# Kernel tuning notes

Measured on AMD Instinct MI355X. Metric: run time of the kernel, lower is better.

## Reference

```python
"""Hybrid diffusion / flow-matching backbone over a context-prefixed latent token stream.

DEPTH post-norm (DeepNorm) layers. Each layer:
  1) adaLN modulation (shift/scale/gate from SiLU(c) for latent tokens, SiLU(c_ctx) for context tokens)
  2) parallel token mixers on the same modulated input, fed by ONE combined input projection:
     A) bidirectional gated linear attention (GLA, chunked, low-rank data-dependent key decay)
     B) multi-head latent attention (low-rank q / kv compression, decoupled 2-D axial rotary key)
     C) bidirectional RWKV-7 time mixing (vector-valued state, data-dependent decay, in-context rate)
     each branch projected to D_MODEL, merged by per-channel sigmoid gates, then one output projection
  3) x <- LayerNorm(alpha * x + gate * mixer(x))
  4) adaLN-modulated squared-ReLU MLP, x <- LayerNorm(alpha * x + gate * mlp(x))
Context tokens share all weights, read only context tokens; latent tokens read context + latent.

Inputs: x (BATCH, SEQ, D_MODEL), c (BATCH, D_MODEL), ctx (BATCH, CTX_LEN, D_MODEL), c_ctx (D_MODEL,),
per-layer parameters stacked on a leading DEPTH axis.
Output: latent stream (BATCH, SEQ, D_MODEL).
"""
import jax, jax.numpy as jnp
from jax import lax
import numpy as np

D_MODEL = 1024
BATCH = 4
SEQ = 4096
DEPTH = 4

GRID_W = 64
CTX_LEN = 256
N_MOD = 6
GLA_HEADS = 4
GLA_DK = 64
GLA_DV = 128
GLA_GATE_RANK = 16
GLA_GATE_TEMP = 16.0
GLA_CHUNK = 64
MLA_HEADS = 8
MLA_Q_RANK = 384
MLA_KV_RANK = 256
MLA_NOPE = 64
MLA_ROPE = 32
MLA_DV = 64
MLA_SCALE = (MLA_NOPE + MLA_ROPE) ** -0.5
ATTN_BLOCK = 128
ROPE_BASE = 10000.0
RWKV_HEADS = 8
RWKV_HEAD = 64
RWKV_DECAY_RANK = 64
RWKV_AAA_RANK = 64
RWKV_GATE_RANK = 128
RWKV_GN_EPS = 64e-5
BRANCH_W = 512
N_BRANCH = 3
D_FF = 4 * D_MODEL
GLA_COLS = 2 * GLA_HEADS * GLA_DK + 2 * GLA_HEADS * GLA_DV + 2 * GLA_GATE_RANK
MLA_COLS = MLA_Q_RANK + MLA_KV_RANK + MLA_ROPE
RWKV_COLS = 3 * RWKV_HEADS * RWKV_HEAD + 2 * RWKV_DECAY_RANK + 2 * RWKV_AAA_RANK + RWKV_GATE_RANK
GATE_COLS = N_BRANCH * D_MODEL
N_IN = GLA_COLS + MLA_COLS + RWKV_COLS + GATE_COLS


def _split(z, sizes):
    idx = [int(i) for i in np.cumsum(sizes)[:-1]]
    return jnp.split(z, idx, axis=-1)


def _to_heads(a, n_heads):
    a = a.reshape(a.shape[:-1] + (n_heads, a.shape[-1] // n_heads))
    return jnp.swapaxes(a, -2, -3)


def _from_heads(a):
    a = jnp.swapaxes(a, -2, -3)
    return a.reshape(a.shape[:-2] + (-1,))


def _normalize(x, eps=1e-5):
    xf = x.astype(jnp.float32)
    mu = jnp.mean(xf, axis=-1, keepdims=True)
    var = jnp.mean(jnp.square(xf - mu), axis=-1, keepdims=True)
    return (xf - mu) * lax.rsqrt(var + eps)


def layer_norm(x, g, b):
    return (_normalize(x) * g + b).astype(x.dtype)


def modulate(x, shift, scale):
    return (_normalize(x, 1e-6) * (1.0 + scale) + shift).astype(x.dtype)


def rms_norm(x, g, eps=1e-6):
    xf = x.astype(jnp.float32)
    return (xf * lax.rsqrt(jnp.mean(xf * xf, axis=-1, keepdims=True) + eps) * g).astype(x.dtype)


def _stack_dirs(a, axis):
    return jnp.stack([a, jnp.flip(a, axis)])


def _flip_second(a2, axis):
    return jnp.stack([a2[0], jnp.flip(a2[1], axis)])


def _merge_dirs(y2, axis):
    return y2[0] + jnp.flip(y2[1], axis)


def _axial_rope(rows):
    n_axis = MLA_ROPE // 4
    inv = ROPE_BASE ** (-jnp.arange(n_axis, dtype=jnp.float32) / n_axis)
    row = jnp.repeat(jnp.arange(rows, dtype=jnp.float32), GRID_W)
    col = jnp.tile(jnp.arange(GRID_W, dtype=jnp.float32), rows)
    ang = jnp.concatenate([row[:, None] * inv, col[:, None] * inv], axis=-1)
    return jnp.cos(ang), jnp.sin(ang)


def _rope(x, cos, sin):
    x1, x2 = jnp.split(x, 2, axis=-1)
    return jnp.concatenate([x1 * cos - x2 * sin, x1 * sin + x2 * cos], axis=-1).astype(x.dtype)


def _gla_scan(q, k, v, logg, s0):
    """q, k, logg: (2, B, H, T, dk); v: (2, B, H, T, dv); s0: (2, B, H, dk, dv)."""
    T = q.shape[-2]
    n = T // GLA_CHUNK

    def chunk(a):
        return a.astype(jnp.float32).reshape(a.shape[:-2] + (n, GLA_CHUNK, a.shape[-1]))

    qc, kc, vc = chunk(q), chunk(k), chunk(v)
    b = jnp.cumsum(chunk(logg), axis=-2)
    b_last = b[..., -1:, :]
    q_in = qc * jnp.exp(b)
    k_in = kc * jnp.exp(-b)
    k_st = kc * jnp.exp(b_last - b)
    mask = jnp.tril(jnp.ones((GLA_CHUNK, GLA_CHUNK), dtype=bool))
    att = jnp.where(mask, jnp.einsum("...cd,...sd->...cs", q_in, k_in), 0.0)
    o_intra = jnp.einsum("...cs,...sv->...cv", att, vc)
    u = jnp.einsum("...cd,...cv->...dv", k_st, vc)
    decay = jnp.exp(b_last[..., 0, :])

    def step(s, xs):
        d, u_n = xs
        return d[..., None] * s + u_n, s

    s_fin, s_prev = lax.scan(step, s0, (jnp.moveaxis(decay, -2, 0), jnp.moveaxis(u, -3, 0)))
    o_inter = jnp.einsum("...cd,...dv->...cv", q_in, jnp.moveaxis(s_prev, 0, -3))
    o = (o_intra + o_inter).reshape(v.shape)
    return o.astype(v.dtype), s_fin


def _gla_prep(z, gk_up, gk_b):
    hk, hv, r = GLA_HEADS * GLA_DK, GLA_HEADS * GLA_DV, GLA_GATE_RANK
    q, k, v, gd_f, gd_b, og = _split(z, [hk, hk, hv, r, r, hv])
    gd = jnp.stack([gd_f, gd_b])
    logg = jax.nn.log_sigmoid((jnp.einsum("gbtr,grk->gbtk", gd, gk_up) + gk_b[:, None, None, :]).astype(jnp.float32)) / GLA_GATE_TEMP
    q = _to_heads(q, GLA_HEADS) * GLA_DK ** -0.5
    return (_stack_dirs(q, -2), _stack_dirs(_to_heads(k, GLA_HEADS), -2),
            _stack_dirs(_to_heads(v, GLA_HEADS), -2), _flip_second(_to_heads(logg, GLA_HEADS), -2), og)


def gla_branch(z, zc, gk_up, gk_b, norm_g, need_ctx):
    qc, kc, vc, gc, ogc = _gla_prep(zc, gk_up, gk_b)
    s0 = jnp.zeros((2, zc.shape[0], GLA_HEADS, GLA_DK, GLA_DV), jnp.float32)
    oc, s_ctx = _gla_scan(qc, kc, vc, gc, s0)
    q, k, v, g, og = _gla_prep(z, gk_up, gk_b)
    o, _ = _gla_scan(q, k, v, g, s_ctx)

    def post(o2, gate):
        o_h = rms_norm(_merge_dirs(o2, -2), norm_g)
        return (_from_heads(o_h) * jax.nn.silu(gate)).astype(z.dtype)

    return post(o, og), (post(oc, ogc) if need_ctx else None)


def _mla_proj(z, q_norm_g, kv_norm_g, w_uq, w_ukv):
    B, T, _ = z.shape
    qd, kvd, kr = _split(z, [MLA_Q_RANK, MLA_KV_RANK, MLA_ROPE])
    q = (rms_norm(qd, q_norm_g) @ w_uq).reshape(B, T, MLA_HEADS, MLA_NOPE + MLA_ROPE)
    kv = (rms_norm(kvd, kv_norm_g) @ w_ukv).reshape(B, T, MLA_HEADS, MLA_NOPE + MLA_DV)
    return q[..., :MLA_NOPE], q[..., MLA_NOPE:], kv[..., :MLA_NOPE], kr, kv[..., MLA_NOPE:]


def _mla_keys(k_nope, k_rope):
    B, T, H, _ = k_nope.shape
    return jnp.concatenate([k_nope, jnp.broadcast_to(k_rope[:, :, None, :], (B, T, H, MLA_ROPE))], axis=-1)


def _attend(q, k, v):
    s = jnp.einsum("bqhd,bkhd->bhqk", q, k).astype(jnp.float32) * MLA_SCALE
    p = jax.nn.softmax(s, axis=-1).astype(v.dtype)
    return jnp.einsum("bhqk,bkhv->bqhv", p, v)


def mla_branch(z, zc, q_norm_g, kv_norm_g, w_uq, w_ukv, cos, sin, need_ctx):
    B, T, _ = z.shape
    qn_c, qr_c, kn_c, kr_c, v_c = _mla_proj(zc, q_norm_g, kv_norm_g, w_uq, w_ukv)
    k_c = _mla_keys(kn_c, kr_c)
    qn, qr, kn, kr, v = _mla_proj(z, q_norm_g, kv_norm_g, w_uq, w_ukv)
    q = jnp.concatenate([qn, _rope(qr, cos[:, None, :], sin[:, None, :])], axis=-1)
    k = _mla_keys(kn, _rope(kr, cos, sin))
    k_all = jnp.concatenate([k_c, k], axis=1)
    v_all = jnp.concatenate([v_c, v], axis=1)
    nb = T // ATTN_BLOCK
    q_blocks = jnp.swapaxes(q.reshape(B, nb, ATTN_BLOCK, MLA_HEADS, MLA_NOPE + MLA_ROPE), 0, 1)
    o = lax.map(lambda qb: _attend(qb, k_all, v_all), q_blocks)
    y = jnp.swapaxes(o, 0, 1).reshape(B, T, MLA_HEADS * MLA_DV)
    yc = None
    if need_ctx:
        q_c = jnp.concatenate([qn_c, qr_c], axis=-1)
        yc = _attend(q_c, k_c, v_c).reshape(B, zc.shape[1], MLA_HEADS * MLA_DV)
    return y, yc


def _token_shift(z, mu):
    prev = jnp.pad(z[:, :-1], ((0, 0), (1, 0), (0, 0)))
    nxt = jnp.pad(z[:, 1:], ((0, 0), (0, 1), (0, 0)))
    return z + mu[0] * (prev - z) + mu[1] * (nxt - z)


def _rh(a):
    return a.reshape(a.shape[:-1] + (RWKV_HEADS, RWKV_HEAD))


def _rwkv_prep(z, shift_mu, w0, w_up, a0, a_up, g_up, k_k, k_a):
    W = RWKV_HEADS * RWKV_HEAD
    zs = _token_shift(z, shift_mu)
    r, k, v, wd_f, wd_b, ad_f, ad_b, gd = _split(
        zs, [W, W, W, RWKV_DECAY_RANK, RWKV_DECAY_RANK, RWKV_AAA_RANK, RWKV_AAA_RANK, RWKV_GATE_RANK])
    wd = jnp.stack([wd_f, wd_b])
    ad = jnp.stack([ad_f, ad_b])
    w_raw = (w0[:, None, None, :] + jnp.einsum("gbtr,grc->gbtc", jnp.tanh(wd), w_up)).astype(jnp.float32)
    decay = jnp.exp(-jnp.exp(-jax.nn.softplus(-w_raw) - 0.5))
    a = jax.nn.sigmoid(a0[:, None, None, :] + jnp.einsum("gbtr,grc->gbtc", ad, a_up))
    g = jax.nn.sigmoid(gd) @ g_up
    kk = _rh(k * k_k)
    kk = kk * lax.rsqrt(jnp.sum(kk * kk, axis=-1, keepdims=True) + 1e-12)
    k_eff = k * (1.0 + (a - 1.0) * k_a)
    return _rh(r), _rh(decay), _rh(k_eff), _rh(v), kk, _rh(a), g


def _rwkv_scan(r, w, k, v, kk, b, s0):
    """All inputs (2, B, T, H, N); state s0 (2, B, H, N_v, N_k)."""
    xs = tuple(jnp.moveaxis(a.astype(jnp.float32), 2, 0) for a in (r, w, k, v, kk, b))

    def step(s, xt):
        r_t, w_t, k_t, v_t, kk_t, b_t = xt
        sa = -jnp.einsum("...vk,...k->...v", s, kk_t)
        s = s * w_t[..., None, :] + sa[..., :, None] * b_t[..., None, :] + v_t[..., :, None] * k_t[..., None, :]
        return s, jnp.einsum("...vk,...k->...v", s, r_t)

    s_fin, y = lax.scan(step, s0, xs)
    return jnp.moveaxis(y, 0, 2), s_fin


def rwkv_branch(z, zc, shift_mu, w0, w_up, a0, a_up, g_up, k_k, k_a, r_k, ln_g, ln_b, need_ctx):
    r_k_h = r_k.reshape(RWKV_HEADS, RWKV_HEAD)

    def run(zz, s0):
        r, w, k_eff, v, kk, a, g = _rwkv_prep(zz, shift_mu, w0, w_up, a0, a_up, g_up, k_k, k_a)
        y2, s_fin = _rwkv_scan(_stack_dirs(r, 1), _flip_second(w, 1), _flip_second(k_eff, 1),
                               _stack_dirs(v, 1), _stack_dirs(kk, 1), _flip_second(kk[None] * a, 1), s0)
        return y2, s_fin, (r, k_eff, v, g)

    def post(y2, r, k_eff, v, g):
        B, T = y2.shape[1], y2.shape[2]
        y = _merge_dirs(y2, 1)
        mu = jnp.mean(y, axis=-1, keepdims=True)
        var = jnp.mean(jnp.square(y - mu), axis=-1, keepdims=True)
        yn = ((y - mu) * lax.rsqrt(var + RWKV_GN_EPS)).reshape(B, T, -1) * ln_g + ln_b
        bonus = jnp.sum(jnp.sum(r[None] * k_eff * r_k_h, axis=-1, keepdims=True) * v[None], axis=0)
        return ((yn + bonus.reshape(B, T, -1)) * g).astype(z.dtype)

    s0 = jnp.zeros((2, zc.shape[0], RWKV_HEADS, RWKV_HEAD, RWKV_HEAD), jnp.float32)
    y2c, s_ctx, aux_c = run(zc, s0)
    y2, _, aux = run(z, s_ctx)
    return post(y2, *aux), (post(y2c, *aux_c) if need_ctx else None)


def _merge(ya, yb, yr, zg, w_branch, w_out):
    u = jnp.einsum("btnw,nwd->btnd", jnp.stack([ya, yb, yr], axis=2), w_branch)
    gates = jax.nn.sigmoid(zg.reshape(zg.shape[:-1] + (N_BRANCH, D_MODEL)))
    return jnp.sum(gates * u, axis=2) @ w_out


def _mlp(h, w1, w2):
    return jnp.square(jax.nn.relu(h @ w1)) @ w2


def setup_inputs(seed: int = 0) -> dict:
    key = jax.random.key(seed)
    ks = iter(jax.random.split(key, 40))

    def nrm(shape, scale=1.0):
        return scale * jax.random.normal(next(ks), shape, jnp.float32)

    def unif(shape, lo, hi):
        return jax.random.uniform(next(ks), shape, jnp.float32, lo, hi)

    D, L, W = D_MODEL, DEPTH, BRANCH_W
    beta = (8.0 * DEPTH) ** -0.25
    hk = GLA_HEADS * GLA_DK
    return {
        "x": nrm((BATCH, SEQ, D)),
        "c": nrm((BATCH, D)),
        "ctx": nrm((BATCH, CTX_LEN, D)),
        "c_ctx": nrm((D,)),
        "ada_w": nrm((L, D, N_MOD * D), 0.5 * D ** -0.5),
        "ada_b": nrm((L, N_MOD * D), 0.02),
        "w_in": nrm((L, D, N_IN), D ** -0.5),
        "gla_gk_up": nrm((L, 2, GLA_GATE_RANK, hk), GLA_GATE_RANK ** -0.5),
        "gla_gk_b": nrm((L, 2, hk), 0.5),
        "gla_norm_g": 1.0 + nrm((L, GLA_DV), 0.05),
        "mla_q_norm_g": 1.0 + nrm((L, MLA_Q_RANK), 0.05),
        "mla_kv_norm_g": 1.0 + nrm((L, MLA_KV_RANK), 0.05),
        "mla_w_uq": nrm((L, MLA_Q_RANK, MLA_HEADS * (MLA_NOPE + MLA_ROPE)), MLA_Q_RANK ** -0.5),
        "mla_w_ukv": nrm((L, MLA_KV_RANK, MLA_HEADS * (MLA_NOPE + MLA_DV)), MLA_KV_RANK ** -0.5),
        "rwkv_shift_mu": unif((L, 2, RWKV_COLS), 0.0, 0.5),
        "rwkv_w0": unif((L, 2, W), -4.0, 0.0),
        "rwkv_w_up": nrm((L, 2, RWKV_DECAY_RANK, W), 0.5 * RWKV_DECAY_RANK ** -0.5),
        "rwkv_a0": nrm((L, 2, W), 0.1),
        "rwkv_a_up": nrm((L, 2, RWKV_AAA_RANK, W), 0.5 * RWKV_AAA_RANK ** -0.5),
        "rwkv_g_up": nrm((L, RWKV_GATE_RANK, W), RWKV_GATE_RANK ** -0.5),
        "rwkv_k_k": 0.85 + nrm((L, W), 0.05),
        "rwkv_k_a": 1.0 + nrm((L, W), 0.05),
        "rwkv_r_k": nrm((L, W), 0.1),
        "rwkv_ln_g": 1.0 + nrm((L, W), 0.05),
        "rwkv_ln_b": nrm((L, W), 0.02),
        "w_branch": nrm((L, N_BRANCH, W, D), W ** -0.5),
        "w_out": nrm((L, D, D), beta * D ** -0.5),
        "ln1_g": 1.0 + nrm((L, D), 0.05),
        "ln1_b": nrm((L, D), 0.02),
        "mlp_w1": nrm((L, D, D_FF), D ** -0.5),
        "mlp_w2": nrm((L, D_FF, D), beta * D_FF ** -0.5),
        "ln2_g": 1.0 + nrm((L, D), 0.05),
        "ln2_b": nrm((L, D), 0.02),
    }


def reference(x, c, ctx, c_ctx, ada_w, ada_b, w_in, gla_gk_up, gla_gk_b, gla_norm_g,
              mla_q_norm_g, mla_kv_norm_g, mla_w_uq, mla_w_ukv, rwkv_shift_mu, rwkv_w0, rwkv_w_up,
              rwkv_a0, rwkv_a_up, rwkv_g_up, rwkv_k_k, rwkv_k_a, rwkv_r_k, rwkv_ln_g, rwkv_ln_b,
              w_branch, w_out, ln1_g, ln1_b, mlp_w1, mlp_w2, ln2_g, ln2_b):
    B, T, D = x.shape
    rows = T // GRID_W
    cos, sin = _axial_rope(rows)
    alpha = (2.0 * DEPTH) ** 0.25
    col_sizes = [GLA_COLS, MLA_COLS, RWKV_COLS, GATE_COLS]
    xc = ctx
    for l in range(DEPTH):
        need_ctx = l < DEPTH - 1
        mod = (jax.nn.silu(c) @ ada_w[l] + ada_b[l]).reshape(B, N_MOD, 1, D)
        modc = (jax.nn.silu(c_ctx) @ ada_w[l] + ada_b[l]).reshape(N_MOD, 1, D)
        z = modulate(x, mod[:, 0], mod[:, 1]) @ w_in[l]
        zc = modulate(xc, modc[0], modc[1]) @ w_in[l]
        za, zb, zr, zg = _split(z, col_sizes)
        zac, zbc, zrc, zgc = _split(zc, col_sizes)
        ya, yac = gla_branch(za, zac, gla_gk_up[l], gla_gk_b[l], gla_norm_g[l], need_ctx)
        yb, ybc = mla_branch(zb, zbc, mla_q_norm_g[l], mla_kv_norm_g[l], mla_w_uq[l], mla_w_ukv[l],
                             cos, sin, need_ctx)
        yr, yrc = rwkv_branch(zr, zrc, rwkv_shift_mu[l], rwkv_w0[l], rwkv_w_up[l], rwkv_a0[l],
                              rwkv_a_up[l], rwkv_g_up[l], rwkv_k_k[l], rwkv_k_a[l], rwkv_r_k[l],
                              rwkv_ln_g[l], rwkv_ln_b[l], need_ctx)
        x = layer_norm(alpha * x + mod[:, 2] * _merge(ya, yb, yr, zg, w_branch[l], w_out[l]),
                       ln1_g[l], ln1_b[l])
        x = layer_norm(alpha * x + mod[:, 5] * _mlp(modulate(x, mod[:, 3], mod[:, 4]), mlp_w1[l], mlp_w2[l]),
                       ln2_g[l], ln2_b[l])
        if need_ctx:
            xc = layer_norm(alpha * xc + modc[2] * _merge(yac, ybc, yrc, zgc, w_branch[l], w_out[l]),
                            ln1_g[l], ln1_b[l])
            xc = layer_norm(alpha * xc + modc[5] * _mlp(modulate(xc, modc[3], modc[4]), mlp_w1[l], mlp_w2[l]),
                            ln2_g[l], ln2_b[l])
    return x
```

## Files before the change

### kernel.hip

```cpp
#include <hip/hip_runtime.h>
#include <hip/hip_cooperative_groups.h>
#include <cstdio>
#include <cstdint>
namespace cg = cooperative_groups;

typedef _Float16 h16;
typedef _Float16 h16x8 __attribute__((ext_vector_type(8)));
typedef _Float16 h16x4 __attribute__((ext_vector_type(4)));
typedef float f32x16 __attribute__((ext_vector_type(16)));
typedef float f32x4 __attribute__((ext_vector_type(4)));

#define DEVI __device__ __forceinline__
DEVI int threadIdx_x_raw() { return (int)__builtin_amdgcn_workitem_id_x(); }

#define PROBE 0
constexpr int D = 1024, NB = 4, SEQ = 4096, CTX = 256, DEPTH = 4;
constexpr int SB = SEQ + CTX;
constexpr int NR = NB * SB;
constexpr int ZW = 4160;
constexpr int ZMLA = 1568, ZRW = 2240;
constexpr int NIN = 7232;
constexpr int DFF = 4096;
constexpr int LDS_BYTES = 74752;
constexpr int NSCAN_BPC = 2;
constexpr int NSCAN = 64 * NSCAN_BPC;
constexpr int NGLA = 128;
constexpr int TSTEPS = SB + 1;
constexpr int NCHUNK = (TSTEPS + 15) / 16;

struct P {
  const float *x, *c, *ctx, *c_ctx, *ada_w, *ada_b, *w_in, *gk_up, *gk_b, *gla_ng, *qn_g, *kvn_g, *w_uq, *w_ukv,
      *mu, *w0, *w_up, *a0, *a_up, *g_up, *k_k, *k_a, *r_k, *rln_g, *rln_b, *w_branch, *w_out, *ln1_g, *ln1_b,
      *w1, *w2, *ln2_g, *ln2_b;
  float *XL, *XC, *MOD, *ROPE, *INVN;
  unsigned* CTR;
  unsigned* BAR;
  h16 *HLO, *HHI, *H, *Z, *WIN, *UQ, *UKV, *WB, *WO, *WUP, *AUP, *GUP, *LW, *AA, *G, *Y2, *Q, *K, *VT, *YA, *OFB, *W1T, *W2T, *M;
  unsigned short *QIN, *KIN;
  float* DEC;
};

DEVI int tidx() { int t = threadIdx_x_raw(); asm volatile("" : "+v"(t)); return t; }
DEVI float wsum(float v) {
#pragma unroll
  for (int o = 32; o; o >>= 1) v += __shfl_xor(v, o);
  return v;
}
DEVI float sigm(float x) { return 1.f / (1.f + __expf(-x)); }
DEVI unsigned pk2(float a, float b) {
  auto h = __builtin_amdgcn_cvt_pkrtz(a, b);
  return __builtin_bit_cast(unsigned, h);
}
DEVI unsigned pk2n(float a, float b) {
  h16 x = (h16)a, y = (h16)b;
  unsigned short ux = __builtin_bit_cast(unsigned short, x), uy = __builtin_bit_cast(unsigned short, y);
  return (unsigned)ux | ((unsigned)uy << 16);
}
DEVI unsigned f2bf(float f) { unsigned u = __builtin_bit_cast(unsigned, f); u += 0x7fffu + ((u >> 16) & 1u); return u >> 16; }
DEVI float h2f(unsigned short u) { return (float)__builtin_bit_cast(h16, u); }
DEVI void st4h(h16* dst, float a, float b, float c, float d) {
  uint2 u; u.x = pk2n(a, b); u.y = pk2n(c, d);
  *(uint2*)dst = u;
}
DEVI float* xrow(const P& p, int r) {
  int b = r / SB, s = r - b * SB;
  return s < CTX ? p.XC + (size_t)(b * CTX + s) * D : p.XL + (size_t)(b * SEQ + s - CTX) * D;
}
DEVI int maprow(int dir, int b, int n) {
  if (dir == 0) return b * SB + n;
  return n < CTX ? b * SB + (CTX - 1 - n) : b * SB + (SB + CTX - 1 - n);
}


#define XB_TMO      128
#define XB_XCNT(j)  (256  + 64 * (j))
#define XB_XSUB(j)  (1280 + 64 * (j))
#define XB_XGEN(j)  (2304 + 64 * (j))
#define XB_TOP      3328
#define XB_TOPGEN   3392
#define XCD_BAR_WORDS 3456
#define XB_SPIN_CAP (1u << 22)
#define LAS __attribute__((address_space(3)))
DEVI unsigned xb_ld(unsigned* p) { return __hip_atomic_load(p, __ATOMIC_RELAXED, __HIP_MEMORY_SCOPE_AGENT); }
DEVI unsigned xb_add(unsigned* p, unsigned v) { return __hip_atomic_fetch_add(p, v, __ATOMIC_RELAXED, __HIP_MEMORY_SCOPE_AGENT); }
DEVI unsigned xb_xcc_id() { return (unsigned)__builtin_amdgcn_s_getreg((3 << 11) | 20) & 0xFu; }
#define XB_SPIN(cond, bar) do { unsigned _sp = 0; while (cond) { __builtin_amdgcn_s_sleep(1); \
    if ((++_sp & 255u) == 0u) { if (xb_ld(&(bar)[XB_TMO])) break; if (_sp > XB_SPIN_CAP) { atomicAdd(&(bar)[XB_TMO], 1u); break; } } } } while (0)
struct XcdBarrier { unsigned* bar; unsigned x; volatile LAS unsigned* st; };
DEVI XcdBarrier xcd_barrier_post(unsigned* bar, volatile LAS unsigned* st) {
  XcdBarrier b; b.bar = bar; b.x = xb_xcc_id(); b.st = st;
  if (threadIdx_x_raw() == 0) (void)xb_add(&bar[XB_XCNT(b.x)], 1u);
  return b;
}
DEVI void xcd_barrier_complete(unsigned* bar, unsigned x, unsigned& nloc, unsigned& nx) {
  const unsigned G = gridDim.x;
  unsigned sum, cnt, mine, sp = 0u;
  for (;;) {
    sum = 0u; cnt = 0u; mine = 0u;
#pragma unroll
    for (unsigned j = 0; j < 16; ++j) { const unsigned c = xb_ld(&bar[XB_XCNT(j)]); sum += c; cnt += (c > 0u) ? 1u : 0u; mine = (j == x) ? c : mine; }
    if (sum == G) break;
    __builtin_amdgcn_s_sleep(1);
    if ((++sp & 255u) == 0u) { if (xb_ld(&bar[XB_TMO])) break; if (sp > XB_SPIN_CAP) { atomicAdd(&bar[XB_TMO], 1u); break; } }
  }
  nloc = mine > 0u ? mine : 1u; nx = cnt > 0u ? cnt : 1u;
}
DEVI void xcd_barrier(const XcdBarrier& b) {
  asm volatile("s_waitcnt vmcnt(0)" ::: "memory");
  __syncthreads();
  if (threadIdx_x_raw() == 0) {
    unsigned* bar = b.bar;
    __builtin_amdgcn_s_waitcnt(0);
    unsigned nloc = b.st[0], nx = b.st[1];
    if (nloc == 0u) { xcd_barrier_complete(bar, b.x, nloc, nx); b.st[0] = nloc; b.st[1] = nx; }
    const unsigned old = xb_add(&bar[XB_XSUB(b.x)], 1u);
    const unsigned gen = old / nloc;
    if (old + 1u == (gen + 1u) * nloc) {
      __builtin_amdgcn_fence(__ATOMIC_RELEASE, "agent");
      asm volatile("s_waitcnt vmcnt(0)" ::: "memory");
      const unsigned og = xb_add(&bar[XB_TOP], 1u);
      const unsigned tg = og / nx;
      if (og + 1u == (tg + 1u) * nx) xb_add(&bar[XB_TOPGEN], 1u);
      else XB_SPIN(xb_ld(&bar[XB_TOPGEN]) == tg, bar);
      __builtin_amdgcn_fence(__ATOMIC_ACQUIRE, "agent");
      xb_add(&bar[XB_XGEN(b.x)], 1u);
      asm volatile("s_waitcnt vmcnt(0)" ::: "memory");
    } else {
      XB_SPIN(xb_ld(&bar[XB_XGEN(b.x)]) == gen, bar);
      __builtin_amdgcn_fence(__ATOMIC_ACQUIRE, "agent");
      asm volatile("s_waitcnt vmcnt(0)" ::: "memory");
    }
  }
  __syncthreads();
}

DEVI void phase0(const P& p, char* smem) {
  const int tid = tidx();
  float* sc = (float*)smem;
  float* red = sc + 5 * 1024;
  for (int i = tid; i < 5 * 1024; i += 256) {
    int g = i >> 10, k = i & 1023;
    float v = g < 4 ? p.c[g * D + k] : p.c_ctx[k];
    sc[i] = v * sigm(v);
  }
  __syncthreads();
  for (int job = blockIdx.x; job < DEPTH * 96; job += gridDim.x) {
    int l = job / 96, n0 = (job % 96) * 64;
    int kq = tid >> 6, cc = tid & 63;
    const float* w = p.ada_w + ((size_t)l * D + kq * 256) * 6144 + n0 + cc;
    float a0 = 0, a1 = 0, a2 = 0, a3 = 0, a4 = 0;
#pragma unroll 8
    for (int k = 0; k < 256; ++k) {
      float wv = w[(size_t)k * 6144];
      int kk = kq * 256 + k;
      a0 += sc[kk] * wv; a1 += sc[1024 + kk] * wv; a2 += sc[2048 + kk] * wv; a3 += sc[3072 + kk] * wv; a4 += sc[4096 + kk] * wv;
    }
    red[(kq * 5 + 0) * 64 + cc] = a0; red[(kq * 5 + 1) * 64 + cc] = a1; red[(kq * 5 + 2) * 64 + cc] = a2;
    red[(kq * 5 + 3) * 64 + cc] = a3; red[(kq * 5 + 4) * 64 + cc] = a4;
    __syncthreads();
    for (int i = tid; i < 320; i += 256) {
      int g = i >> 6, c2 = i & 63;
      float s = red[(0 * 5 + g) * 64 + c2] + red[(1 * 5 + g) * 64 + c2] + red[(2 * 5 + g) * 64 + c2] + red[(3 * 5 + g) * 64 + c2];
      p.MOD[((size_t)l * 5 + g) * 6144 + n0 + c2] = s + p.ada_b[l * 6144 + n0 + c2];
    }
    __syncthreads();
  }
  for (int i = blockIdx.x * 256 + tid; i < SEQ * 16; i += gridDim.x * 256) {
    int s = i >> 4, j = i & 15;
    float pos = (float)(j < 8 ? (s >> 6) : (s & 63));
    float inv = exp2f(-(float)(j & 7) * (13.287712379549449f / 8.f));
    float ang = pos * inv;
    p.ROPE[s * 32 + j] = cosf(ang);
    p.ROPE[s * 32 + 16 + j] = sinf(ang);
  }
  if (blockIdx.x == 0 && tid < 64) p.CTR[tid] = 0;
}

struct CE { const float* src; h16* dst; const float* scale; int K, N; };
DEVI CE get_ce(const P& p, int l, int e) {
  CE c; c.scale = nullptr;
  switch (e) {
    case 0: c.src = p.w_in + (size_t)l * D * NIN; c.dst = p.WIN; c.K = D; c.N = NIN; break;
    case 1: c.src = p.w_uq + (size_t)l * 384 * 768; c.dst = p.UQ; c.K = 384; c.N = 768; c.scale = p.qn_g + l * 384; break;
    case 2: c.src = p.w_ukv + (size_t)l * 256 * 1024; c.dst = p.UKV; c.K = 256; c.N = 1024; c.scale = p.kvn_g + l * 256; break;
    case 3: case 4: case 5: c.src = p.w_branch + ((size_t)l * 3 + (e - 3)) * 512 * D; c.dst = p.WB + (size_t)(e - 3) * D * 512; c.K = 512; c.N = D; break;
    case 6: c.src = p.w_out + (size_t)l * D * D; c.dst = p.WO; c.K = D; c.N = D; break;
    case 7: case 8: c.src = p.w_up + ((size_t)l * 2 + (e - 7)) * 64 * 512; c.dst = p.WUP + (size_t)(e - 7) * 512 * 64; c.K = 64; c.N = 512; break;
    case 9: case 10: c.src = p.a_up + ((size_t)l * 2 + (e - 9)) * 64 * 512; c.dst = p.AUP + (size_t)(e - 9) * 512 * 64; c.K = 64; c.N = 512; break;
    case 11: c.src = p.g_up + (size_t)l * 128 * 512; c.dst = p.GUP; c.K = 128; c.N = 512; break;
    case 12: c.src = p.w1 + (size_t)l * D * DFF; c.dst = p.W1T; c.K = D; c.N = DFF; break;
    default: c.src = p.w2 + (size_t)l * DFF * D; c.dst = p.W2T; c.K = DFF; c.N = D; break;
  }
  return c;
}
DEVI void conv_tile(const CE& e, int tile, char* smem) {
  float* s = (float*)smem;
  const int tid = tidx();
  int ntn = e.N >> 6;
  int kt = tile / ntn, nt = tile - kt * ntn;
  {
    int r = tid >> 4, c4 = (tid & 15) * 4;
#pragma unroll
    for (int rr = 0; rr < 4; ++rr) {
      int k = r + 16 * rr;
      float4 v = *(const float4*)(e.src + (size_t)(kt * 64 + k) * e.N + nt * 64 + c4);
      float sc = e.scale ? e.scale[kt * 64 + k] : 1.f;
      s[k * 65 + c4 + 0] = v.x * sc; s[k * 65 + c4 + 1] = v.y * sc; s[k * 65 + c4 + 2] = v.z * sc; s[k * 65 + c4 + 3] = v.w * sc;
    }
  }
  __syncthreads();
  {
    int n = tid >> 2, kq = (tid & 3) * 16;
    uint4 u0, u1;
    u0.x = pk2n(s[(kq + 0) * 65 + n], s[(kq + 1) * 65 + n]); u0.y = pk2n(s[(kq + 2) * 65 + n], s[(kq + 3) * 65 + n]);
    u0.z = pk2n(s[(kq + 4) * 65 + n], s[(kq + 5) * 65 + n]); u0.w = pk2n(s[(kq + 6) * 65 + n], s[(kq + 7) * 65 + n]);
    u1.x = pk2n(s[(kq + 8) * 65 + n], s[(kq + 9) * 65 + n]); u1.y = pk2n(s[(kq + 10) * 65 + n], s[(kq + 11) * 65 + n]);
    u1.z = pk2n(s[(kq + 12) * 65 + n], s[(kq + 13) * 65 + n]); u1.w = pk2n(s[(kq + 14) * 65 + n], s[(kq + 15) * 65 + n]);
    h16* d = e.dst + (size_t)(nt * 64 + n) * e.K + kt * 64 + kq;
    *(uint4*)d = u0; *(uint4*)(d + 8) = u1;
  }
  __syncthreads();
}
DEVI void conv_phase(const P& p, int l, int e0, int e1, char* smem) {
  int total = 0;
  for (int e = e0; e < e1; ++e) { CE c = get_ce(p, l, e); total += (c.K >> 6) * (c.N >> 6); }
  for (int t = blockIdx.x; t < total; t += gridDim.x) {
    int tt = t;
    for (int e = e0; e < e1; ++e) {
      CE c = get_ce(p, l, e);
      int nt = (c.K >> 6) * (c.N >> 6);
      if (tt < nt) { conv_tile(c, tt, smem); break; }
      tt -= nt;
    }
  }
}

DEVI void ln_phase(const P& p, int l, int which) {
  const int lane = tidx() & 63;
  const int wid = blockIdx.x * 4 + (tidx() >> 6), nw = gridDim.x * 4;
  for (int r = wid; r < NR; r += nw) {
    int b = r / SB, s = r - b * SB;
    if (which == 2 && s < CTX) continue;
    int g = s < CTX ? 4 : b;
    float* xr = xrow(p, r);
    const float* src = xr;
    if (which == 0 && l == 0) src = s < CTX ? p.ctx + (size_t)(b * CTX + s) * D : p.x + (size_t)(b * SEQ + s - CTX) * D;
    float4 v[4];
#pragma unroll
    for (int i = 0; i < 4; ++i) v[i] = *(const float4*)(src + i * 256 + lane * 4);
    bool do_ln = !(which == 0 && l == 0);
    if (do_ln) {
      const float* gg = which == 1 ? p.ln1_g + l * D : p.ln2_g + (which == 2 ? 3 : l - 1) * D;
      const float* bb = which == 1 ? p.ln1_b + l * D : p.ln2_b + (which == 2 ? 3 : l - 1) * D;
      float sm = 0;
#pragma unroll
      for (int i = 0; i < 4; ++i) sm += v[i].x + v[i].y + v[i].z + v[i].w;
      float mean = wsum(sm) * (1.f / D);
      float sq = 0;
#pragma unroll
      for (int i = 0; i < 4; ++i) {
        v[i].x -= mean; v[i].y -= mean; v[i].z -= mean; v[i].w -= mean;
        sq += v[i].x * v[i].x + v[i].y * v[i].y + v[i].z * v[i].z + v[i].w * v[i].w;
      }
      float rs = rsqrtf(wsum(sq) * (1.f / D) + 1e-5f);
#pragma unroll
      for (int i = 0; i < 4; ++i) {
        float4 g4 = *(const float4*)(gg + i * 256 + lane * 4), b4 = *(const float4*)(bb + i * 256 + lane * 4);
        v[i].x = v[i].x * rs * g4.x + b4.x; v[i].y = v[i].y * rs * g4.y + b4.y;
        v[i].z = v[i].z * rs * g4.z + b4.z; v[i].w = v[i].w * rs * g4.w + b4.w;
      }
    }
#pragma unroll
    for (int i = 0; i < 4; ++i) *(float4*)(xr + i * 256 + lane * 4) = v[i];
    if (which == 2) continue;
    const float* shf = p.MOD + ((size_t)l * 5 + g) * 6144 + (which == 0 ? 0 : 3) * D;
    const float* scl = shf + D;
    float sm = 0;
#pragma unroll
    for (int i = 0; i < 4; ++i) sm += v[i].x + v[i].y + v[i].z + v[i].w;
    float mean = wsum(sm) * (1.f / D);
    float sq = 0;
#pragma unroll
    for (int i = 0; i < 4; ++i) {
      v[i].x -= mean; v[i].y -= mean; v[i].z -= mean; v[i].w -= mean;
      sq += v[i].x * v[i].x + v[i].y * v[i].y + v[i].z * v[i].z + v[i].w * v[i].w;
    }
    float rs = rsqrtf(wsum(sq) * (1.f / D) + 1e-6f);
    h16* hr = p.H + (size_t)r * D;
#pragma unroll
    for (int i = 0; i < 4; ++i) {
      float4 s4 = *(const float4*)(shf + i * 256 + lane * 4), c4 = *(const float4*)(scl + i * 256 + lane * 4);
      st4h(hr + i * 256 + lane * 4, v[i].x * rs * (1.f + c4.x) + s4.x, v[i].y * rs * (1.f + c4.y) + s4.y,
           v[i].z * rs * (1.f + c4.z) + s4.z, v[i].w * rs * (1.f + c4.w) + s4.w);
    }
  }
}

constexpr int GLD = 72;
template <bool ROWSQ, int NI = 2>
DEVI void gemm_main(const h16* __restrict__ A, int lda, const h16* __restrict__ Bt, int ldb, int K, int m0, int n0, int nmax,
                    char* smem, f32x16 (&acc)[2][NI], float* rowsq) {
  h16* As = (h16*)smem;
  h16* Bs = As + 2 * 128 * GLD;
  const int tid = tidx(), lane = tid & 63, wv = tid >> 6;
  const int wm = wv >> 1, wn = wv & 1, l31 = lane & 31, hh = lane >> 5;
  const int lrow = tid >> 3, lkc = (tid & 7) * 8;
  uint4 ga[4], gb[2 * NI];
  float sq[4] = {0.f, 0.f, 0.f, 0.f};
  const h16* Ap = A + (size_t)(m0 + lrow) * lda + lkc;
  const h16* Bp = Bt + (size_t)(n0 + lrow) * ldb + lkc;
#pragma unroll
  for (int i = 0; i < 4; ++i) ga[i] = *(const uint4*)(Ap + (size_t)(32 * i) * lda);
#pragma unroll
  for (int i = 0; i < 2 * NI; ++i)
    gb[i] = (n0 + lrow + 32 * i < nmax) ? *(const uint4*)(Bp + (size_t)(32 * i) * ldb) : make_uint4(0, 0, 0, 0);
  const int KT = K >> 6;
#pragma unroll
  for (int i = 0; i < 4; ++i) *(uint4*)(As + (lrow + 32 * i) * GLD + lkc) = ga[i];
#pragma unroll
  for (int i = 0; i < 2 * NI; ++i) *(uint4*)(Bs + (lrow + 32 * i) * GLD + lkc) = gb[i];
  __syncthreads();
  for (int kt = 0; kt < KT; ++kt) {
    const int buf = kt & 1;
    if (ROWSQ) {
#pragma unroll
      for (int i = 0; i < 4; ++i) {
        h16x8 hv = __builtin_bit_cast(h16x8, ga[i]);
#pragma unroll
        for (int j = 0; j < 8; ++j) { float f = (float)hv[j]; sq[i] += f * f; }
      }
    }
    if (kt + 1 < KT) {
#pragma unroll
      for (int i = 0; i < 4; ++i) ga[i] = *(const uint4*)(Ap + (size_t)(32 * i) * lda + (kt + 1) * 64);
#pragma unroll
      for (int i = 0; i < 2 * NI; ++i)
        gb[i] = (n0 + lrow + 32 * i < nmax) ? *(const uint4*)(Bp + (size_t)(32 * i) * ldb + (kt + 1) * 64) : make_uint4(0, 0, 0, 0);
    }
    const h16* as = As + buf * 128 * GLD + (wm * 64 + l31) * GLD + hh * 8;
    const h16* bs = Bs + buf * 128 * GLD + (wn * 32 * NI + l31) * GLD + hh * 8;
#pragma unroll
    for (int ks = 0; ks < 4; ++ks) {
      h16x8 a0 = *(const h16x8*)(as + ks * 16), a1 = *(const h16x8*)(as + 32 * GLD + ks * 16);
#pragma unroll
      for (int ni = 0; ni < NI; ++ni) {
        h16x8 b0 = *(const h16x8*)(bs + ni * 32 * GLD + ks * 16);
        acc[0][ni] = __builtin_amdgcn_mfma_f32_32x32x16_f16(b0, a0, acc[0][ni], 0, 0, 0);
        acc[1][ni] = __builtin_amdgcn_mfma_f32_32x32x16_f16(b0, a1, acc[1][ni], 0, 0, 0);
      }
    }
    if (kt + 1 < KT) {
      h16* ad = As + (buf ^ 1) * 128 * GLD;
      h16* bd = Bs + (buf ^ 1) * 128 * GLD;
#pragma unroll
      for (int i = 0; i < 4; ++i) *(uint4*)(ad + (lrow + 32 * i) * GLD + lkc) = ga[i];
#pragma unroll
      for (int i = 0; i < 2 * NI; ++i) *(uint4*)(bd + (lrow + 32 * i) * GLD + lkc) = gb[i];
    }
    __syncthreads();
  }
  if (ROWSQ) {
#pragma unroll
    for (int i = 0; i < 4; ++i) {
      float s = sq[i];
      s += __shfl_xor(s, 1); s += __shfl_xor(s, 2); s += __shfl_xor(s, 4);
      if ((tid & 7) == 0) rowsq[lrow + 32 * i] = s;
    }
    __syncthreads();
  }
}
DEVI void zero_acc(f32x16 (&acc)[2][2]) {
#pragma unroll
  for (int i = 0; i < 2; ++i)
#pragma unroll
    for (int j = 0; j < 2; ++j)
#pragma unroll
      for (int r = 0; r < 16; ++r) acc[i][j][r] = 0.f;
}
template <class F>
DEVI void epi_quads(const f32x16 (&acc)[2][2], int m0, int n0, F f) {
  const int lane = tidx() & 63, wv = tidx() >> 6;
  const int wm = wv >> 1, wn = wv & 1, l31 = lane & 31, hh = lane >> 5;
#pragma unroll
  for (int mi = 0; mi < 2; ++mi)
#pragma unroll
    for (int ni = 0; ni < 2; ++ni)
#pragma unroll
      for (int g = 0; g < 4; ++g)
        f(m0 + wm * 64 + mi * 32 + l31, n0 + wn * 64 + ni * 32 + 8 * g + 4 * hh, acc[mi][ni][4 * g], acc[mi][ni][4 * g + 1],
          acc[mi][ni][4 * g + 2], acc[mi][ni][4 * g + 3]);
}

DEVI void inproj_phase(const P& p, char* smem) {
  constexpr int MT = NR / 128, NT = (ZW + 127) / 128;
  for (int job = blockIdx.x; job < MT * NT; job += gridDim.x) {
    int nt = job / MT, mt = job - nt * MT;
    f32x16 acc[2][2]; zero_acc(acc);
    gemm_main<false>(p.H, D, p.WIN, D, D, mt * 128, nt * 128, ZW, smem, acc, nullptr);
    epi_quads(acc, mt * 128, nt * 128, [&](int m, int n, float v0, float v1, float v2, float v3) {
      if (n < ZW) {
        st4h(p.Z + (size_t)m * ZW + n, v0, v1, v2, v3);
        if (n >= ZRW) {
          if ((m & 63) == 0) st4h(p.HLO + (size_t)(m >> 6) * 1920 + n - ZRW, v0, v1, v2, v3);
          if ((m & 63) == 63) st4h(p.HHI + (size_t)(m >> 6) * 1920 + n - ZRW, v0, v1, v2, v3);
        }
      }
    });
  }
}

DEVI void shift_job(const P& p, int l, int j, char* smem) {
  h16* raw = (h16*)smem;
  const int tid = tidx(), lane = tid & 63;
  const int r0 = j * 64;
  const int s0 = r0 % SB;
  const bool first = (s0 == 0) || (s0 == CTX);
  const bool last = (s0 + 64 == CTX) || (s0 + 64 == SB);
  for (int slab = 0; slab < 8; ++slab) {
    const int c0 = slab * 256;
    const int ncols = slab == 7 ? 128 : 256;
    const int cpr = ncols >> 3;
    for (int c = tid; c < 66 * cpr; c += 256) {
      int row = c / cpr, ch = (c - row * cpr) * 8;
      uint4 v = make_uint4(0, 0, 0, 0);
      if (row == 0) { if (!first) v = *(const uint4*)(p.HHI + (size_t)(j - 1) * 1920 + c0 + ch); }
      else if (row == 65) { if (!last) v = *(const uint4*)(p.HLO + (size_t)(j + 1) * 1920 + c0 + ch); }
      else v = *(const uint4*)(p.Z + (size_t)(r0 + row - 1) * ZW + ZRW + c0 + ch);
      *(uint4*)(raw + row * 264 + ch) = v;
    }
    __syncthreads();
    if (tid < ncols) {
      const int col = c0 + tid;
      const float mup = p.mu[(size_t)l * 2 * 1920 + col], mun = p.mu[(size_t)l * 2 * 1920 + 1920 + col];
      const bool isk = (col >= 512 && col < 1024);
      const float kkp = isk ? p.k_k[l * 512 + col - 512] : 0.f;
      float prev = (float)raw[tid], cur = (float)raw[264 + tid];
      h16* zc = p.Z + (size_t)r0 * ZW + ZRW + col;
      for (int t = 0; t < 64; ++t) {
        float nxt = (float)raw[(t + 2) * 264 + tid];
        float o = cur + mup * (prev - cur) + mun * (nxt - cur);
        float ov = o;
        if (col >= 1536 && col < 1664) ov = tanhf(o);
        else if (col >= 1792) ov = sigm(o);
        zc[(size_t)t * ZW] = (h16)ov;
        if (isk) {
          float q = o * kkp;
          float ss = wsum(q * q);
          if (lane == 0) p.INVN[(size_t)(r0 + t) * 8 + ((col - 512) >> 6)] = rsqrtf(ss + 1e-12f);
        }
        prev = cur; cur = nxt;
      }
    }
    __syncthreads();
  }
}

DEVI void mla_up_job(const P& p, int job, char* smem) {
  constexpr int MT = NR / 128;
  float* rowsq = (float*)(smem + 2 * 2 * 128 * GLD * 2);
  const int tid = tidx();
  f32x16 acc[2][2]; zero_acc(acc);
  if (job < MT * 6) {
    int nt = job / MT, mt = job - nt * MT;
    gemm_main<true>(p.Z + ZMLA, ZW, p.UQ, 384, 384, mt * 128, nt * 128, 768, smem, acc, rowsq);
    const int m0 = mt * 128, n0 = nt * 128;
    const int lane = tid & 63, wv = tid >> 6, wm = wv >> 1, wn = wv & 1, l31 = lane & 31, hh = lane >> 5;
    const float qs = 0.10206207261596575f * 1.4426950408889634f;
#pragma unroll
    for (int mi = 0; mi < 2; ++mi) {
      const int ml = wm * 64 + mi * 32 + l31, m = m0 + ml;
      const float sc = rsqrtf(rowsq[ml] * (1.f / 384.f) + 1e-6f) * qs;
      const int sp = m % SB;
      const bool lat = sp >= CTX;
      const float* rp = p.ROPE + (size_t)(lat ? sp - CTX : 0) * 32;
#pragma unroll
      for (int ni = 0; ni < 2; ++ni) {
        const int nb = n0 + wn * 64 + ni * 32;
        h16* qd = p.Q + (size_t)m * 768 + nb;
        const bool ropet = (nb % 96) == 64;
        if (ropet && lat) {
#pragma unroll
          for (int g = 0; g < 2; ++g) {
            float o1[4], o2[4];
#pragma unroll
            for (int jj = 0; jj < 4; ++jj) {
              int i = 8 * g + 4 * hh + jj;
              float x1 = acc[mi][ni][4 * g + jj] * sc, x2 = acc[mi][ni][4 * (g + 2) + jj] * sc;
              float cs = rp[i], sn = rp[16 + i];
              o1[jj] = x1 * cs - x2 * sn; o2[jj] = x1 * sn + x2 * cs;
            }
            st4h(qd + 8 * g + 4 * hh, o1[0], o1[1], o1[2], o1[3]);
            st4h(qd + 16 + 8 * g + 4 * hh, o2[0], o2[1], o2[2], o2[3]);
          }
        } else {
#pragma unroll
          for (int g = 0; g < 4; ++g)
            st4h(qd + 8 * g + 4 * hh, acc[mi][ni][4 * g] * sc, acc[mi][ni][4 * g + 1] * sc, acc[mi][ni][4 * g + 2] * sc, acc[mi][ni][4 * g + 3] * sc);
        }
      }
    }
  } else {
    int j2 = job - MT * 6;
    int nt = j2 / MT, mt = j2 - nt * MT;
    gemm_main<true>(p.Z + ZMLA + 384, ZW, p.UKV, 256, 256, mt * 128, nt * 128, 1024, smem, acc, rowsq);
    const int m0 = mt * 128;
    epi_quads(acc, m0, 0, [&](int m, int n, float v0, float v1, float v2, float v3) {
      const float sc = rsqrtf(rowsq[m - m0] * (1.f / 256.f) + 1e-6f);
      if (n < 64) st4h(p.K + (size_t)m * 768 + nt * 96 + n, v0 * sc, v1 * sc, v2 * sc, v3 * sc);
      else {
        int b = m / SB, s = m - b * SB;
        h16* vt = p.VT + ((size_t)(b * 8 + nt) * 64 + (n - 64)) * SB + s;
        vt[0] = (h16)(v0 * sc); vt[SB] = (h16)(v1 * sc); vt[2 * SB] = (h16)(v2 * sc); vt[3 * SB] = (h16)(v3 * sc);
      }
    });
    {
      int row = tid >> 1, sub = tid & 1;
      int m = m0 + row;
      int sp = m % SB;
      const h16* kr = p.Z + (size_t)m * ZW + ZMLA + 640 + sub * 8;
      h16x8 x1 = *(const h16x8*)kr, x2 = *(const h16x8*)(kr + 16);
      h16* kd = p.K + (size_t)m * 768 + nt * 96 + 64 + sub * 8;
      if (sp >= CTX) {
        const float* rp = p.ROPE + (size_t)(sp - CTX) * 32 + sub * 8;
        h16x8 o1, o2;
#pragma unroll
        for (int i = 0; i < 8; ++i) {
          float a = (float)x1[i], b2 = (float)x2[i], cs = rp[i], sn = rp[16 + i];
          o1[i] = (h16)(a * cs - b2 * sn); o2[i] = (h16)(a * sn + b2 * cs);
        }
        *(h16x8*)kd = o1; *(h16x8*)(kd + 16) = o2;
      } else { *(h16x8*)kd = x1; *(h16x8*)(kd + 16) = x2; }
    }
  }
}

DEVI void lowrank_job(const P& p, int l, int job, char* smem) {
  constexpr int MT = NR / 128;
  int mat = job / (MT * 4), rem = job - mat * MT * 4;
  int nt = rem / MT, mt = rem - nt * MT;
  f32x16 acc[2][2]; zero_acc(acc);
  if (mat < 2) {
    const int dir = mat;
    gemm_main<false>(p.Z + ZRW + 1536 + dir * 64, ZW, p.WUP + (size_t)dir * 512 * 64, 64, 64, mt * 128, nt * 128, 512, smem, acc, nullptr);
    const float* w0 = p.w0 + ((size_t)l * 2 + dir) * 512;
    h16* dst = p.LW + (size_t)dir * NR * 512;
    epi_quads(acc, mt * 128, nt * 128, [&](int m, int n, float v0, float v1, float v2, float v3) {
      float4 b = *(const float4*)(w0 + n);
      const float e = 0.6065306597126334f;
      st4h(dst + (size_t)m * 512 + n, sigm(v0 + b.x) * e, sigm(v1 + b.y) * e, sigm(v2 + b.z) * e, sigm(v3 + b.w) * e);
    });
  } else if (mat < 4) {
    const int dir = mat - 2;
    gemm_main<false>(p.Z + ZRW + 1664 + dir * 64, ZW, p.AUP + (size_t)dir * 512 * 64, 64, 64, mt * 128, nt * 128, 512, smem, acc, nullptr);
    const float* a0 = p.a0 + ((size_t)l * 2 + dir) * 512;
    h16* dst = p.AA + (size_t)dir * NR * 512;
    epi_quads(acc, mt * 128, nt * 128, [&](int m, int n, float v0, float v1, float v2, float v3) {
      float4 b = *(const float4*)(a0 + n);
      st4h(dst + (size_t)m * 512 + n, sigm(v0 + b.x), sigm(v1 + b.y), sigm(v2 + b.z), sigm(v3 + b.w));
    });
  } else {
    gemm_main<false>(p.Z + ZRW + 1792, ZW, p.GUP, 128, 128, mt * 128, nt * 128, 512, smem, acc, nullptr);
    epi_quads(acc, mt * 128, nt * 128, [&](int m, int n, float v0, float v1, float v2, float v3) {
      st4h(p.G + (size_t)m * 512 + n, v0, v1, v2, v3);
    });
  }
}

DEVI void attn_job(const P& p, int job, char* smem) {
  h16* Ks = (h16*)smem;
  h16* Vs = Ks + 2 * 64 * 104;
  const int tid = tidx(), lane = tid & 63, wv = tid >> 6, l31 = lane & 31, hh = lane >> 5;
  int b, h, q0, nk;
  if (job < 1024) { b = job >> 8; h = (job >> 5) & 7; q0 = b * SB + CTX + (job & 31) * 128; nk = SB; }
  else { int j = job - 1024; b = j >> 4; h = (j >> 1) & 7; q0 = b * SB + (j & 1) * 128; nk = CTX; }
  const int NKT = nk >> 6;
  const h16* Kg = p.K + (size_t)(b * SB) * 768 + h * 96;
  const h16* Vg = p.VT + (size_t)(b * 8 + h) * 64 * SB;
  h16x8 qf[6];
  {
    const h16* qp = p.Q + (size_t)(q0 + wv * 32 + l31) * 768 + h * 96 + hh * 8;
#pragma unroll
    for (int ds = 0; ds < 6; ++ds) qf[ds] = *(const h16x8*)(qp + ds * 16);
  }
  uint4 gk[3], gv[2];
  int krow[3], kcol[3];
#pragma unroll
  for (int i = 0; i < 3; ++i) { int c = tid + 256 * i; krow[i] = c / 12; kcol[i] = (c - krow[i] * 12) * 8; }
  const int vrow = tid >> 3, vcol = (tid & 7) * 8;
#pragma unroll
  for (int i = 0; i < 3; ++i) gk[i] = *(const uint4*)(Kg + (size_t)krow[i] * 768 + kcol[i]);
#pragma unroll
  for (int i = 0; i < 2; ++i) gv[i] = *(const uint4*)(Vg + (size_t)(vrow + 32 * i) * SB + vcol);
#pragma unroll
  for (int i = 0; i < 3; ++i) *(uint4*)(Ks + krow[i] * 104 + kcol[i]) = gk[i];
#pragma unroll
  for (int i = 0; i < 2; ++i) *(uint4*)(Vs + (vrow + 32 * i) * 72 + vcol) = gv[i];
  __syncthreads();
  f32x16 o0, o1;
#pragma unroll
  for (int r = 0; r < 16; ++r) { o0[r] = 0.f; o1[r] = 0.f; }
  float mrun = -1e30f, lsum = 0.f;
  for (int kt = 0; kt < NKT; ++kt) {
    const int buf = kt & 1;
    if (kt + 1 < NKT) {
#pragma unroll
      for (int i = 0; i < 3; ++i) gk[i] = *(const uint4*)(Kg + (size_t)((kt + 1) * 64 + krow[i]) * 768 + kcol[i]);
#pragma unroll
      for (int i = 0; i < 2; ++i) gv[i] = *(const uint4*)(Vg + (size_t)(vrow + 32 * i) * SB + (kt + 1) * 64 + vcol);
    }
    const h16* ks = Ks + buf * 64 * 104 + l31 * 104 + hh * 8;
    f32x16 s0, s1;
#pragma unroll
    for (int r = 0; r < 16; ++r) { s0[r] = 0.f; s1[r] = 0.f; }
#pragma unroll
    for (int ds = 0; ds < 6; ++ds) {
      h16x8 a0 = *(const h16x8*)(ks + ds * 16), a1 = *(const h16x8*)(ks + 32 * 104 + ds * 16);
      s0 = __builtin_amdgcn_mfma_f32_32x32x16_f16(a0, qf[ds], s0, 0, 0, 0);
      s1 = __builtin_amdgcn_mfma_f32_32x32x16_f16(a1, qf[ds], s1, 0, 0, 0);
    }
    float mx = s0[0];
#pragma unroll
    for (int r = 1; r < 16; ++r) mx = fmaxf(mx, s0[r]);
#pragma unroll
    for (int r = 0; r < 16; ++r) mx = fmaxf(mx, s1[r]);
    mx = fmaxf(mx, __shfl_xor(mx, 32));
    const float mnew = fmaxf(mrun, mx);
    const float alpha = __builtin_amdgcn_exp2f(mrun - mnew);
    mrun = mnew;
    float ps = 0.f;
#pragma unroll
    for (int r = 0; r < 16; ++r) { s0[r] = __builtin_amdgcn_exp2f(s0[r] - mnew); ps += s0[r]; }
#pragma unroll
    for (int r = 0; r < 16; ++r) { s1[r] = __builtin_amdgcn_exp2f(s1[r] - mnew); ps += s1[r]; }
    lsum = lsum * alpha + ps;
#pragma unroll
    for (int r = 0; r < 16; ++r) { o0[r] *= alpha; o1[r] *= alpha; }
    const h16* vs = Vs + buf * 64 * 72 + l31 * 72 + 4 * hh;
#pragma unroll
    for (int k2 = 0; k2 < 2; ++k2) {
#pragma unroll
      for (int s2 = 0; s2 < 2; ++s2) {
        uint4 pu;
        if (k2 == 0) { pu.x = pk2(s0[8 * s2], s0[8 * s2 + 1]); pu.y = pk2(s0[8 * s2 + 2], s0[8 * s2 + 3]); pu.z = pk2(s0[8 * s2 + 4], s0[8 * s2 + 5]); pu.w = pk2(s0[8 * s2 + 6], s0[8 * s2 + 7]); }
        else { pu.x = pk2(s1[8 * s2], s1[8 * s2 + 1]); pu.y = pk2(s1[8 * s2 + 2], s1[8 * s2 + 3]); pu.z = pk2(s1[8 * s2 + 4], s1[8 * s2 + 5]); pu.w = pk2(s1[8 * s2 + 6], s1[8 * s2 + 7]); }
        h16x8 pf = __builtin_bit_cast(h16x8, pu);
        const int kb = k2 * 32 + 16 * s2;
        uint2 va = *(const uint2*)(vs + kb), vb = *(const uint2*)(vs + kb + 8);
        uint2 vc = *(const uint2*)(vs + 32 * 72 + kb), vd = *(const uint2*)(vs + 32 * 72 + kb + 8);
        h16x8 vf0 = __builtin_bit_cast(h16x8, make_uint4(va.x, va.y, vb.x, vb.y));
        h16x8 vf1 = __builtin_bit_cast(h16x8, make_uint4(vc.x, vc.y, vd.x, vd.y));
        o0 = __builtin_amdgcn_mfma_f32_32x32x16_f16(vf0, pf, o0, 0, 0, 0);
        o1 = __builtin_amdgcn_mfma_f32_32x32x16_f16(vf1, pf, o1, 0, 0, 0);
      }
    }
    if (kt + 1 < NKT) {
      h16* kd = Ks + (buf ^ 1) * 64 * 104;
      h16* vd = Vs + (buf ^ 1) * 64 * 72;
#pragma unroll
      for (int i = 0; i < 3; ++i) *(uint4*)(kd + krow[i] * 104 + kcol[i]) = gk[i];
#pragma unroll
      for (int i = 0; i < 2; ++i) *(uint4*)(vd + (vrow + 32 * i) * 72 + vcol) = gv[i];
    }
    __syncthreads();
  }
  const float ltot = lsum + __shfl_xor(lsum, 32);
  const float inv = 1.f / ltot;
  h16* yo = p.Z + (size_t)(q0 + wv * 32 + l31) * ZW + ZMLA + h * 64 + 4 * hh;
#pragma unroll
  for (int g = 0; g < 4; ++g) {
    st4h(yo + 8 * g, o0[4 * g] * inv, o0[4 * g + 1] * inv, o0[4 * g + 2] * inv, o0[4 * g + 3] * inv);
    st4h(yo + 32 + 8 * g, o1[4 * g] * inv, o1[4 * g + 1] * inv, o1[4 * g + 2] * inv, o1[4 * g + 3] * inv);
  }
}

struct Slot { float w[64], bb[64], ke[64], vv[64]; h16 ah[4][64]; int yoff; int pad[3]; };
struct LSet { uint4 lw, a, k, v, r; float inv; int yoff; };
DEVI void scan_job(const P& p, int l, int job, char* smem) {
  constexpr int RGB = 4 / NSCAN_BPC;
  constexpr int NLD = (4 - RGB) * 64;
  static_assert(NLD == 128, "loader mapping assumes 128 loader threads");
  typedef float f2 __attribute__((ext_vector_type(2)));
  Slot* sl = (Slot*)smem;
  const int tid = tidx(), lane = tid & 63, wv = tid >> 6;
  const int chain = job / NSCAN_BPC, part = job - chain * NSCAN_BPC;
  const int dir = chain >> 5, b = (chain >> 3) & 3, h = chain & 7;
  for (int i = tid; i < 32 * 128; i += 256) { int s = i >> 7, e = i & 127; sl[s].ah[2 + (e >> 6)][e & 63] = (h16)0.f; }
  if (wv >= RGB) {
    const int lt = tid - RGB * 64;
    const int st = lt >> 3, c8 = (lt & 7) * 8;
    const float4 kkA = *(const float4*)(p.k_k + l * 512 + h * 64 + c8), kkB = *(const float4*)(p.k_k + l * 512 + h * 64 + c8 + 4);
    const float4 kaA = *(const float4*)(p.k_a + l * 512 + h * 64 + c8), kaB = *(const float4*)(p.k_a + l * 512 + h * 64 + c8 + 4);
    const h16* LWd = p.LW + (size_t)dir * NR * 512 + h * 64 + c8;
    const h16* AAd = p.AA + (size_t)dir * NR * 512 + h * 64 + c8;
    const h16* Zr = p.Z + ZRW + h * 64 + c8;
    auto lload = [&](int ci, LSet& g) {
      const uint4 z = make_uint4(0, 0, 0, 0);
      g.lw = z; g.a = z; g.k = z; g.v = z; g.r = z; g.inv = 0.f; g.yoff = -1;
      if (ci >= NCHUNK) return;
      const int n = ci * 16 + st;
      if (n < SB) {
        const int row = maprow(dir, b, n);
        g.lw = *(const uint4*)(LWd + (size_t)row * 512);
        g.a = *(const uint4*)(AAd + (size_t)row * 512);
        g.k = *(const uint4*)(Zr + (size_t)row * ZW + 512);
        g.v = *(const uint4*)(Zr + (size_t)row * ZW + 1024);
        g.inv = p.INVN[(size_t)row * 8 + h];
      }
      if (n >= 1 && n <= SB) {
        const int row = maprow(dir, b, n - 1);
        g.r = *(const uint4*)(Zr + (size_t)row * ZW);
        g.yoff = row * 512;
      }
    };
    auto lstore = [&](const LSet& g, int buf) {
      Slot& s = sl[buf * 16 + st];
      const h16x8 lw = __builtin_bit_cast(h16x8, g.lw), a = __builtin_bit_cast(h16x8, g.a), k = __builtin_bit_cast(h16x8, g.k), v = __builtin_bit_cast(h16x8, g.v);
      const float kkp[8] = {kkA.x, kkA.y, kkA.z, kkA.w, kkB.x, kkB.y, kkB.z, kkB.w};
      const float kap[8] = {kaA.x, kaA.y, kaA.z, kaA.w, kaB.x, kaB.y, kaB.z, kaB.w};
      float w8[8], b8[8], e8[8], v8[8], q8[8];
#pragma unroll
      for (int i = 0; i < 8; ++i) {
        const float kf = (float)k[i], af = (float)a[i];
        const float kkv = kf * kkp[i] * g.inv;
        w8[i] = __expf(-(float)lw[i]);
        b8[i] = kkv * af;
        e8[i] = kf * (1.f + (af - 1.f) * kap[i]);
        v8[i] = (float)v[i];
        q8[i] = kkv;
      }
      *(float4*)(s.w + c8) = make_float4(w8[0], w8[1], w8[2], w8[3]); *(float4*)(s.w + c8 + 4) = make_float4(w8[4], w8[5], w8[6], w8[7]);
      *(float4*)(s.bb + c8) = make_float4(b8[0], b8[1], b8[2], b8[3]); *(float4*)(s.bb + c8 + 4) = make_float4(b8[4], b8[5], b8[6], b8[7]);
      *(float4*)(s.ke + c8) = make_float4(e8[0], e8[1], e8[2], e8[3]); *(float4*)(s.ke + c8 + 4) = make_float4(e8[4], e8[5], e8[6], e8[7]);
      *(float4*)(s.vv + c8) = make_float4(v8[0], v8[1], v8[2], v8[3]); *(float4*)(s.vv + c8 + 4) = make_float4(v8[4], v8[5], v8[6], v8[7]);
      uint4 u; u.x = pk2n(q8[0], q8[1]); u.y = pk2n(q8[2], q8[3]); u.z = pk2n(q8[4], q8[5]); u.w = pk2n(q8[6], q8[7]);
      *(uint4*)(&s.ah[0][c8]) = u;
      *(uint4*)(&s.ah[1][c8]) = g.r;
      if ((lt & 7) == 0) s.yoff = g.yoff;
    };
    LSet A, B;
    lload(0, A); lload(1, B);
    lstore(A, 0);
    lload(2, A);
    __syncthreads();
    for (int ci = 0; ci < NCHUNK; ci += 2) {
      if (ci + 1 < NCHUNK) lstore(B, 1);
      lload(ci + 3, B);
      __syncthreads();
      if (ci + 1 < NCHUNK) {
        if (ci + 2 < NCHUNK) lstore(A, 0);
        lload(ci + 4, A);
        __syncthreads();
      }
    }
  } else {
    const int c = lane & 15, hq = lane >> 4;
    const int rg = part * RGB + wv;
    f2 S[8];
#pragma unroll
    for (int i = 0; i < 8; ++i) S[i] = (f2){0.f, 0.f};
    uint4 sh0 = make_uint4(0, 0, 0, 0), sh1 = make_uint4(0, 0, 0, 0);
    h16* ybase = p.Y2 + (size_t)dir * NR * 512 + h * 64 + rg * 16 + c;
    __builtin_amdgcn_s_setprio(3);
    __syncthreads();
    for (int ci = 0; ci < NCHUNK; ++ci) {
      const int buf = ci & 1;
      float yv[16];
      h16x8 rA0[2], rA1[2]; float rvv[2]; f2 rw[2][8], rb[2][8], re[2][8];
      {
        const Slot& t = sl[buf * 16];
        rA0[0] = *(const h16x8*)(&t.ah[c & 3][8 * hq]); rA1[0] = *(const h16x8*)(&t.ah[c & 3][32 + 8 * hq]);
        rvv[0] = t.vv[rg * 16 + c];
        const f2* wp = (const f2*)(t.w + 8 * hq); const f2* bp = (const f2*)(t.bb + 8 * hq); const f2* ep = (const f2*)(t.ke + 8 * hq);
#pragma unroll
        for (int i = 0; i < 4; ++i) { rw[0][i] = wp[i]; rw[0][4 + i] = wp[16 + i]; rb[0][i] = bp[i]; rb[0][4 + i] = bp[16 + i]; re[0][i] = ep[i]; re[0][4 + i] = ep[16 + i]; }
      }
#pragma unroll
      for (int s = 0; s < 16; ++s) {
        const int cur = s & 1, nxt = cur ^ 1;
        const f32x4 z4 = {0.f, 0.f, 0.f, 0.f};
        f32x4 acc0 = __builtin_amdgcn_mfma_f32_16x16x32_f16(rA0[cur], __builtin_bit_cast(h16x8, sh0), z4, 0, 0, 0);
        f32x4 acc1 = __builtin_amdgcn_mfma_f32_16x16x32_f16(rA1[cur], __builtin_bit_cast(h16x8, sh1), z4, 0, 0, 0);
        if (s + 1 < 16) {
          const Slot& t = sl[buf * 16 + s + 1];
          rA0[nxt] = *(const h16x8*)(&t.ah[c & 3][8 * hq]); rA1[nxt] = *(const h16x8*)(&t.ah[c & 3][32 + 8 * hq]);
          rvv[nxt] = t.vv[rg * 16 + c];
          const f2* wp = (const f2*)(t.w + 8 * hq); const f2* bp = (const f2*)(t.bb + 8 * hq); const f2* ep = (const f2*)(t.ke + 8 * hq);
#pragma unroll
          for (int i = 0; i < 4; ++i) { rw[nxt][i] = wp[i]; rw[nxt][4 + i] = wp[16 + i]; rb[nxt][i] = bp[i]; rb[nxt][4 + i] = bp[16 + i]; re[nxt][i] = ep[i]; re[nxt][4 + i] = ep[16 + i]; }
        }
        const f2 vv2 = (f2){rvv[cur], rvv[cur]};
        f2 T[8];
#pragma unroll
        for (int i = 0; i < 8; ++i) T[i] = S[i] * rw[cur][i] + vv2 * re[cur][i];
        __builtin_amdgcn_sched_barrier(0);
        yv[s] = acc0[1] + acc1[1];
        const float sa = -(acc0[0] + acc1[0]);
        const f2 sa2 = (f2){sa, sa};
#pragma unroll
        for (int i = 0; i < 8; ++i) S[i] = T[i] + sa2 * rb[cur][i];
        sh0.x = pk2(S[0].x, S[0].y); sh0.y = pk2(S[1].x, S[1].y); sh0.z = pk2(S[2].x, S[2].y); sh0.w = pk2(S[3].x, S[3].y);
        sh1.x = pk2(S[4].x, S[4].y); sh1.y = pk2(S[5].x, S[5].y); sh1.z = pk2(S[6].x, S[6].y); sh1.w = pk2(S[7].x, S[7].y);
      }
      if (lane < 16) {
#pragma unroll
        for (int s = 0; s < 16; ++s) {
          const int yo = sl[buf * 16 + s].yoff;
          if (yo >= 0) ybase[yo] = (h16)yv[s];
        }
      }
      __syncthreads();
    }
    __builtin_amdgcn_s_setprio(0);
  }
}

DEVI void gla_chunk_qk(const P& p, int dir, int b, int h, int ci, float* qi, float* ki, float* lg, const float* gku, const float* gkb, float* tot) {
  const int tid = tidx();
  const int ri = tid >> 2, dq = tid & 3;
  uint4 q0, q1, k0, k1;
  {
    const int row = maprow(dir, b, ci * 64 + ri);
    const h16* zr = p.Z + (size_t)row * ZW;
    q0 = *(const uint4*)(zr + h * 64 + dq * 16); q1 = *(const uint4*)(zr + h * 64 + dq * 16 + 8);
    k0 = *(const uint4*)(zr + 256 + h * 64 + dq * 16); k1 = *(const uint4*)(zr + 256 + h * 64 + dq * 16 + 8);
    uint4 g0 = *(const uint4*)(zr + 1024 + dir * 16), g1 = *(const uint4*)(zr + 1024 + dir * 16 + 8);
    h16x8 gh0 = __builtin_bit_cast(h16x8, g0), gh1 = __builtin_bit_cast(h16x8, g1);
    float gd[16];
#pragma unroll
    for (int j = 0; j < 8; ++j) { gd[j] = (float)gh0[j]; gd[8 + j] = (float)gh1[j]; }
#pragma unroll 4
    for (int dd = 0; dd < 16; ++dd) {
      const int d = dq * 16 + dd;
      float xx = gkb[d];
#pragma unroll
      for (int r = 0; r < 16; ++r) xx += gd[r] * gku[r * 64 + d];
      float ls = fminf(xx, 0.f) - log1pf(__expf(-fabsf(xx)));
      lg[ri * 65 + d] = ls * (1.f / 16.f);
    }
  }
  __syncthreads();
  {
    const int d = tid & 63, part = tid >> 6;
    float run = 0.f;
#pragma unroll 4
    for (int ii = 0; ii < 16; ++ii) { const int i = part * 16 + ii; run += lg[i * 65 + d]; lg[i * 65 + d] = run; }
    tot[part * 64 + d] = run;
  }
  __syncthreads();
  {
    h16x8 qh0 = __builtin_bit_cast(h16x8, q0), qh1 = __builtin_bit_cast(h16x8, q1), kh0 = __builtin_bit_cast(h16x8, k0), kh1 = __builtin_bit_cast(h16x8, k1);
    const int part = ri >> 4;
#pragma unroll
    for (int dd = 0; dd < 16; ++dd) {
      const int d = dq * 16 + dd;
      float off = 0.f;
      if (part > 0) off += tot[d];
      if (part > 1) off += tot[64 + d];
      if (part > 2) off += tot[128 + d];
      const float bb = lg[ri * 65 + d] + off;
      const float qv = dd < 8 ? (float)qh0[dd & 7] : (float)qh1[dd & 7];
      const float kv = dd < 8 ? (float)kh0[dd & 7] : (float)kh1[dd & 7];
      qi[ri * 65 + d] = qv * __expf(bb) * 0.125f;
      ki[ri * 65 + d] = kv * __expf(-bb);
    }
  }
  __syncthreads();
}

DEVI void gla_pre_job(const P& p, int l, int job, char* smem) {
  float* qi = (float*)smem;
  float* ki = qi + 64 * 65;
  float* att = ki + 64 * 65;
  float* vs = att + 64 * 65;
  float* gku = vs + 64 * 65;
  float* gkb = gku + 1024;
  float* tot = gkb + 64;
  const int tid = tidx();
  const int chain = job / 68, ci = job - chain * 68;
  const int dir = chain >> 4, b = (chain >> 2) & 3, h = chain & 3;
  for (int i = tid; i < 1024; i += 256) gku[i] = p.gk_up[(((size_t)l * 2 + dir) * 16 + (i >> 6)) * 256 + h * 64 + (i & 63)];
  if (tid < 64) gkb[tid] = p.gk_b[((size_t)l * 2 + dir) * 256 + h * 64 + tid];
  __syncthreads();
  gla_chunk_qk(p, dir, b, h, ci, qi, ki, att, gku, gkb, tot);
  {
    const int ri2 = tid >> 2, dq2 = tid & 3;
    const int row = maprow(dir, b, ci * 64 + ri2);
    unsigned qp[8], kp[8];
#pragma unroll
    for (int j = 0; j < 8; ++j) {
      qp[j] = f2bf(qi[ri2 * 65 + dq2 * 16 + 2 * j]) | (f2bf(qi[ri2 * 65 + dq2 * 16 + 2 * j + 1]) << 16);
      kp[j] = f2bf(ki[ri2 * 65 + dq2 * 16 + 2 * j]) | (f2bf(ki[ri2 * 65 + dq2 * 16 + 2 * j + 1]) << 16);
    }
    unsigned short* qd = p.QIN + ((size_t)dir * NR + row) * 256 + h * 64 + dq2 * 16;
    unsigned short* kd = p.KIN + ((size_t)dir * NR + row) * 256 + h * 64 + dq2 * 16;
    *(uint4*)qd = make_uint4(qp[0], qp[1], qp[2], qp[3]); *(uint4*)(qd + 8) = make_uint4(qp[4], qp[5], qp[6], qp[7]);
    *(uint4*)kd = make_uint4(kp[0], kp[1], kp[2], kp[3]); *(uint4*)(kd + 8) = make_uint4(kp[4], kp[5], kp[6], kp[7]);
    if (tid < 64) p.DEC[((size_t)chain * 68 + ci) * 64 + tid] = __expf(tot[tid] + tot[64 + tid] + tot[128 + tid] + tot[192 + tid]);
  }
  const int ti = tid >> 4, tj = tid & 15;
  {
    float a[4][4];
#pragma unroll
    for (int x = 0; x < 4; ++x)
#pragma unroll
      for (int y = 0; y < 4; ++y) a[x][y] = 0.f;
    if (tj <= ti) {
#pragma unroll 2
      for (int d = 0; d < 64; ++d) {
        float qa[4], kb[4];
#pragma unroll
        for (int x = 0; x < 4; ++x) { qa[x] = qi[(4 * ti + x) * 65 + d]; kb[x] = ki[(4 * tj + x) * 65 + d]; }
#pragma unroll
        for (int x = 0; x < 4; ++x)
#pragma unroll
          for (int y = 0; y < 4; ++y) a[x][y] += qa[x] * kb[y];
      }
    }
#pragma unroll
    for (int x = 0; x < 4; ++x)
#pragma unroll
      for (int y = 0; y < 4; ++y) att[(4 * ti + x) * 65 + 4 * tj + y] = (4 * tj + y <= 4 * ti + x) ? a[x][y] : 0.f;
  }
  const int ri = tid >> 2, dq = tid & 3;
  const int vrow = maprow(dir, b, ci * 64 + ri);
  h16* Od = p.OFB + (size_t)dir * NR * 512 + h * 128;
#pragma unroll 1
  for (int half = 0; half < 2; ++half) {
    {
      const h16* zv = p.Z + (size_t)vrow * ZW + 512 + h * 128 + half * 64 + dq * 16;
      h16x8 v0 = *(const h16x8*)zv, v1 = *(const h16x8*)(zv + 8);
#pragma unroll
      for (int j = 0; j < 8; ++j) { vs[ri * 65 + dq * 16 + j] = (float)v0[j]; vs[ri * 65 + dq * 16 + 8 + j] = (float)v1[j]; }
    }
    __syncthreads();
    float o[4][4];
#pragma unroll
    for (int x = 0; x < 4; ++x)
#pragma unroll
      for (int y = 0; y < 4; ++y) o[x][y] = 0.f;
    const int smax = 4 * ti + 3;
#pragma unroll 2
    for (int s2 = 0; s2 <= smax; ++s2) {
      float aa[4], vv[4];
#pragma unroll
      for (int x = 0; x < 4; ++x) { aa[x] = att[(4 * ti + x) * 65 + s2]; vv[x] = vs[s2 * 65 + 4 * tj + x]; }
#pragma unroll
      for (int x = 0; x < 4; ++x)
#pragma unroll
        for (int y = 0; y < 4; ++y) o[x][y] += aa[x] * vv[y];
    }
#pragma unroll
    for (int x = 0; x < 4; ++x) {
      const int row = maprow(dir, b, ci * 64 + 4 * ti + x);
      st4h(Od + (size_t)row * 512 + half * 64 + 4 * tj, o[x][0], o[x][1], o[x][2], o[x][3]);
    }
    __syncthreads();
  }
}

DEVI void gla_job(const P& p, int l, int job, char* smem) {
  float* qi = (float*)smem;
  float* ki = qi + 64 * 65;
  float* vs = ki + 64 * 65;
  float* Ss = vs + 64 * 33;
  const int tid = tidx();
  const int dvs = job & 3, chain = job >> 2;
  const int dir = chain >> 4, b = (chain >> 2) & 3, h = chain & 3;
  for (int i = tid; i < 64 * 33; i += 256) Ss[i] = 0.f;
  const int ri = tid >> 2, dq = tid & 3;
  const int t2 = tid >> 3, tj = tid & 7;
  h16* Od = p.OFB + (size_t)dir * NR * 512 + h * 128 + dvs * 32;
  const unsigned short* Qg = p.QIN + (size_t)dir * NR * 256 + h * 64 + dq * 16;
  const unsigned short* Kg = p.KIN + (size_t)dir * NR * 256 + h * 64 + dq * 16;
  const float* Dg = p.DEC + (size_t)chain * 68 * 64 + 2 * t2;
  uint4 gq0, gq1, gk0, gk1, gv; uint2 goa, gob; float gd0, gd1;
  auto pre = [&](int ci) {
    const int row = maprow(dir, b, ci * 64 + ri);
    gq0 = *(const uint4*)(Qg + (size_t)row * 256); gq1 = *(const uint4*)(Qg + (size_t)row * 256 + 8);
    gk0 = *(const uint4*)(Kg + (size_t)row * 256); gk1 = *(const uint4*)(Kg + (size_t)row * 256 + 8);
    gv = *(const uint4*)(p.Z + (size_t)row * ZW + 512 + h * 128 + dvs * 32 + dq * 8);
    const int rowa = maprow(dir, b, ci * 64 + 2 * t2), rowb = maprow(dir, b, ci * 64 + 2 * t2 + 1);
    goa = *(const uint2*)(Od + (size_t)rowa * 512 + 4 * tj); gob = *(const uint2*)(Od + (size_t)rowb * 512 + 4 * tj);
    gd0 = Dg[ci * 64]; gd1 = Dg[ci * 64 + 1];
  };
  pre(0);
  __syncthreads();
  for (int ci = 0; ci < SB / 64; ++ci) {
    {
      const unsigned qa[8] = {gq0.x, gq0.y, gq0.z, gq0.w, gq1.x, gq1.y, gq1.z, gq1.w};
      const unsigned ka[8] = {gk0.x, gk0.y, gk0.z, gk0.w, gk1.x, gk1.y, gk1.z, gk1.w};
#pragma unroll
      for (int j = 0; j < 8; ++j) {
        qi[ri * 65 + dq * 16 + 2 * j] = __builtin_bit_cast(float, qa[j] << 16); qi[ri * 65 + dq * 16 + 2 * j + 1] = __builtin_bit_cast(float, qa[j] & 0xffff0000u);
        ki[ri * 65 + dq * 16 + 2 * j] = __builtin_bit_cast(float, ka[j] << 16); ki[ri * 65 + dq * 16 + 2 * j + 1] = __builtin_bit_cast(float, ka[j] & 0xffff0000u);
      }
      h16x8 vh = __builtin_bit_cast(h16x8, gv);
#pragma unroll
      for (int j = 0; j < 8; ++j) vs[ri * 33 + dq * 8 + j] = (float)vh[j];
    }
    const uint2 oia = goa, oib = gob; const float e0 = gd0, e1 = gd1;
    const int rowa = maprow(dir, b, ci * 64 + 2 * t2), rowb = maprow(dir, b, ci * 64 + 2 * t2 + 1);
    if (ci + 1 < SB / 64) pre(ci + 1);
    __syncthreads();
    {
      h16x4 ha = __builtin_bit_cast(h16x4, oia), hb = __builtin_bit_cast(h16x4, oib);
      float a0[4], a1[4];
#pragma unroll
      for (int y = 0; y < 4; ++y) { a0[y] = (float)ha[y]; a1[y] = (float)hb[y]; }
#pragma unroll 4
      for (int d = 0; d < 64; ++d) {
        const float x0 = qi[(2 * t2) * 65 + d], x1 = qi[(2 * t2 + 1) * 65 + d];
#pragma unroll
        for (int y = 0; y < 4; ++y) { const float v = Ss[d * 33 + 4 * tj + y]; a0[y] += x0 * v; a1[y] += x1 * v; }
      }
      st4h(Od + (size_t)rowa * 512 + 4 * tj, a0[0], a0[1], a0[2], a0[3]);
      st4h(Od + (size_t)rowb * 512 + 4 * tj, a1[0], a1[1], a1[2], a1[3]);
    }
    __syncthreads();
    {
      float a0[4], a1[4];
#pragma unroll
      for (int y = 0; y < 4; ++y) { a0[y] = Ss[(2 * t2) * 33 + 4 * tj + y]; a1[y] = Ss[(2 * t2 + 1) * 33 + 4 * tj + y]; }
#pragma unroll 4
      for (int s2 = 0; s2 < 64; ++s2) {
        const float x0 = ki[s2 * 65 + 2 * t2], x1 = ki[s2 * 65 + 2 * t2 + 1];
#pragma unroll
        for (int y = 0; y < 4; ++y) { const float v = vs[s2 * 33 + 4 * tj + y]; a0[y] += x0 * v; a1[y] += x1 * v; }
      }
#pragma unroll
      for (int y = 0; y < 4; ++y) { Ss[(2 * t2) * 33 + 4 * tj + y] = a0[y] * e0; Ss[(2 * t2 + 1) * 33 + 4 * tj + y] = a1[y] * e1; }
    }
    __syncthreads();
  }
}

DEVI void mixer_phase(const P& p, int l, char* smem, int cslot, int mode = 0) {
  __shared__ int4 sjobv;
  int& sjob = sjobv.x;
  for (int j = blockIdx.x; j < NSCAN + NGLA; j += gridDim.x) {
    if (mode == 1 && j >= NSCAN) break;
    if (mode == 2 && j < NSCAN) continue;
    if (j < NSCAN) {
      scan_job(p, l, j, smem);
#if PROBE == 4
      __syncthreads();
      scan_job(p, l, j, smem);
#endif
    }
    else gla_job(p, l, j - NSCAN, smem);
    __syncthreads();
  }
  if (mode == 1) return;
  const int njobs = (l < DEPTH - 1) ? 1024 + 64 : 1024;
  while (true) {
    if (tidx() == 0) sjob = (int)atomicAdd(p.CTR + cslot, 1u);
    __syncthreads();
    const int j = sjob;
    __syncthreads();
    if (j >= njobs) break;
    attn_job(p, j, smem);
  }
}

DEVI void post_phase(const P& p, int l) {
  const int lane = tidx() & 63;
  const int wid = blockIdx.x * 4 + (tidx() >> 6), nw = gridDim.x * 4;
  const int c8 = lane * 8;
  for (int r = wid; r < NR; r += nw) {
    {
      h16* zr = p.Z + (size_t)r * ZW + ZRW + c8;
      h16x8 yf = *(const h16x8*)(p.Y2 + (size_t)r * 512 + c8), yb = *(const h16x8*)(p.Y2 + (size_t)(NR + r) * 512 + c8);
      h16x8 rr = *(const h16x8*)zr, kk = *(const h16x8*)(zr + 512), vv = *(const h16x8*)(zr + 1024);
      h16x8 af = *(const h16x8*)(p.AA + (size_t)r * 512 + c8), ab = *(const h16x8*)(p.AA + (size_t)(NR + r) * 512 + c8);
      h16x8 gg = *(const h16x8*)(p.G + (size_t)r * 512 + c8);
      float y[8], sm = 0.f;
#pragma unroll
      for (int i = 0; i < 8; ++i) { y[i] = (float)yf[i] + (float)yb[i]; sm += y[i]; }
      sm += __shfl_xor(sm, 1); sm += __shfl_xor(sm, 2); sm += __shfl_xor(sm, 4);
      const float mean = sm * (1.f / 64.f);
      float sq = 0.f;
#pragma unroll
      for (int i = 0; i < 8; ++i) { y[i] -= mean; sq += y[i] * y[i]; }
      sq += __shfl_xor(sq, 1); sq += __shfl_xor(sq, 2); sq += __shfl_xor(sq, 4);
      const float rs = rsqrtf(sq * (1.f / 64.f) + 64e-5f);
      const float* ka = p.k_a + l * 512 + c8; const float* rk = p.r_k + l * 512 + c8;
      const float* lg = p.rln_g + l * 512 + c8; const float* lb = p.rln_b + l * 512 + c8;
      float bs = 0.f;
#pragma unroll
      for (int i = 0; i < 8; ++i) {
        const float kf = (float)kk[i], kav = ka[i];
        const float ke = kf * (1.f + ((float)af[i] - 1.f) * kav) + kf * (1.f + ((float)ab[i] - 1.f) * kav);
        bs += (float)rr[i] * ke * rk[i];
      }
      bs += __shfl_xor(bs, 1); bs += __shfl_xor(bs, 2); bs += __shfl_xor(bs, 4);
      float o[8];
#pragma unroll
      for (int i = 0; i < 8; ++i) o[i] = (y[i] * rs * lg[i] + lb[i] + bs * (float)vv[i]) * (float)gg[i];
      uint4 u; u.x = pk2n(o[0], o[1]); u.y = pk2n(o[2], o[3]); u.z = pk2n(o[4], o[5]); u.w = pk2n(o[6], o[7]);
      *(uint4*)zr = u;
    }
    {
      h16x8 of = *(const h16x8*)(p.OFB + (size_t)r * 512 + c8), ob = *(const h16x8*)(p.OFB + (size_t)(NR + r) * 512 + c8);
      h16x8 og = *(const h16x8*)(p.Z + (size_t)r * ZW + 1056 + c8);
      float o[8], sq = 0.f;
#pragma unroll
      for (int i = 0; i < 8; ++i) { o[i] = (float)of[i] + (float)ob[i]; sq += o[i] * o[i]; }
      sq += __shfl_xor(sq, 1); sq += __shfl_xor(sq, 2); sq += __shfl_xor(sq, 4); sq += __shfl_xor(sq, 8);
      const float rs = rsqrtf(sq * (1.f / 128.f) + 1e-6f);
      const float* ng = p.gla_ng + l * 128 + (c8 & 127);
#pragma unroll
      for (int i = 0; i < 8; ++i) { const float g = (float)og[i]; o[i] = o[i] * rs * ng[i] * (g * sigm(g)); }
      uint4 u; u.x = pk2n(o[0], o[1]); u.y = pk2n(o[2], o[3]); u.z = pk2n(o[4], o[5]); u.w = pk2n(o[6], o[7]);
      *(uint4*)(p.YA + (size_t)r * ZW + c8) = u;
    }
  }
}

DEVI void merge_phase(const P& p, char* smem) {
  constexpr int MT = NR / 128, NT = 16;
  const int lane = tidx() & 63, wv = tidx() >> 6;
  const int wm = wv >> 1, wn = wv & 1, l31 = lane & 31, hh = lane >> 5;
  for (int job = blockIdx.x; job < MT * NT; job += gridDim.x) {
    int nt = job / MT, mt = job - nt * MT;
    float out[2][16];
#pragma unroll
    for (int a = 0; a < 2; ++a)
#pragma unroll
      for (int r = 0; r < 16; ++r) out[a][r] = 0.f;
#pragma unroll 1
    for (int br = 0; br < 3; ++br) {
      const h16* Y = br == 0 ? p.YA : (br == 1 ? p.Z + ZMLA : p.Z + ZRW);
      const int ldy = ZW;
      f32x16 acc[2][1];
#pragma unroll
      for (int a = 0; a < 2; ++a)
#pragma unroll
        for (int r = 0; r < 16; ++r) acc[a][0][r] = 0.f;
      gemm_main<false, 1>(Y, ldy, p.WB + (size_t)br * D * 512, 512, 512, mt * 128, nt * 64, D, smem, acc, nullptr);
      float u[2][16];
#pragma unroll
      for (int a = 0; a < 2; ++a)
#pragma unroll
        for (int r = 0; r < 16; ++r) { u[a][r] = acc[a][0][r]; acc[a][0][r] = 0.f; }
      gemm_main<false, 1>(p.H, D, p.WIN + (size_t)(ZW + br * D) * D, D, D, mt * 128, nt * 64, D, smem, acc, nullptr);
#pragma unroll
      for (int a = 0; a < 2; ++a)
#pragma unroll
        for (int r = 0; r < 16; ++r) out[a][r] += sigm(acc[a][0][r]) * u[a][r];
    }
#pragma unroll
    for (int a = 0; a < 2; ++a)
#pragma unroll
      for (int g = 0; g < 4; ++g)
        st4h(p.M + (size_t)(mt * 128 + wm * 64 + a * 32 + l31) * D + nt * 64 + wn * 32 + 8 * g + 4 * hh, out[a][4 * g], out[a][4 * g + 1],
             out[a][4 * g + 2], out[a][4 * g + 3]);
  }
}

DEVI void resid_gemm_phase(const P& p, int l, const h16* A, int K, const h16* Bt, int gate_idx, char* smem) {
  constexpr int MT = NR / 128, NT = 8;
  const float alpha = 1.6817928305074290f;
  for (int job = blockIdx.x; job < MT * NT; job += gridDim.x) {
    int nt = job / MT, mt = job - nt * MT;
    f32x16 acc[2][2]; zero_acc(acc);
    gemm_main<false>(A, K, Bt, K, K, mt * 128, nt * 128, D, smem, acc, nullptr);
    epi_quads(acc, mt * 128, nt * 128, [&](int m, int n, float v0, float v1, float v2, float v3) {
      int b = m / SB, s = m - b * SB;
      int g = s < CTX ? 4 : b;
      float4 gt = *(const float4*)(p.MOD + ((size_t)l * 5 + g) * 6144 + gate_idx * D + n);
      float* xp = xrow(p, m) + n;
      float4 xv = *(float4*)xp;
      xv.x = alpha * xv.x + gt.x * v0; xv.y = alpha * xv.y + gt.y * v1; xv.z = alpha * xv.z + gt.z * v2; xv.w = alpha * xv.w + gt.w * v3;
      *(float4*)xp = xv;
    });
  }
}
DEVI void mlp1_phase(const P& p, char* smem) {
  constexpr int MT = NR / 128, NT = DFF / 128;
  h16* HID = p.Z;
  for (int job = blockIdx.x; job < MT * NT; job += gridDim.x) {
    int nt = job / MT, mt = job - nt * MT;
    f32x16 acc[2][2]; zero_acc(acc);
    gemm_main<false>(p.H, D, p.W1T, D, D, mt * 128, nt * 128, DFF, smem, acc, nullptr);
    epi_quads(acc, mt * 128, nt * 128, [&](int m, int n, float v0, float v1, float v2, float v3) {
      v0 = fmaxf(v0, 0.f); v1 = fmaxf(v1, 0.f); v2 = fmaxf(v2, 0.f); v3 = fmaxf(v3, 0.f);
      st4h(HID + (size_t)m * DFF + n, v0 * v0, v1 * v1, v2 * v2, v3 * v3);
    });
  }
}

constexpr int PH_PER_LAYER = 11;
constexpr int NPHASES = 1 + DEPTH * PH_PER_LAYER + 1;

DEVI void run_phase(const P& p, int ph, char* smem) {
  if (ph == 0) { phase0(p, smem); return; }
  if (ph == NPHASES - 1) { ln_phase(p, DEPTH, 2); return; }
  const int l = (ph - 1) / PH_PER_LAYER, k = (ph - 1) - l * PH_PER_LAYER;
  switch (k) {
    case 0: ln_phase(p, l, 0); conv_phase(p, l, 0, 12, smem); break;
    case 1: inproj_phase(p, smem);
#if PROBE == 2
      inproj_phase(p, smem);
#endif
      break;
    case 2: {
      constexpr int NSH = NR / 64, NUP = (NR / 128) * 14;
      for (int j = blockIdx.x; j < NSH + NUP; j += gridDim.x) {
        if (j < NSH) shift_job(p, l, j, smem); else mla_up_job(p, j - NSH, smem);
        __syncthreads();
      }
    } break;
    case 3: {
      constexpr int NPRE = 32 * 68, NLR = 5 * 4 * (NR / 128);
      for (int j = blockIdx.x; j < NPRE + NLR; j += gridDim.x) {
        if (j < NPRE) gla_pre_job(p, l, j, smem); else lowrank_job(p, l, j - NPRE, smem);
        __syncthreads();
      }
    } break;
    case 4: mixer_phase(p, l, smem, l);
#if PROBE == 1
      mixer_phase(p, l, smem, 8 + l);
#endif
      break;
    case 5: post_phase(p, l); break;
    case 6: merge_phase(p, smem); conv_phase(p, l, 12, 14, smem); break;
    case 7: resid_gemm_phase(p, l, p.M, D, p.WO, 2, smem); break;
    case 8: ln_phase(p, l, 1); break;
    case 9: mlp1_phase(p, smem);
#if PROBE == 2
      mlp1_phase(p, smem);
#endif
      break;
    default: resid_gemm_phase(p, l, p.Z, DFF, p.W2T, 5, smem); break;
  }
}

__global__ void __launch_bounds__(256, 2) mega(P p, int pb, int pe) {
  extern __shared__ __attribute__((aligned(16))) char smem[];
  cg::grid_group grid = cg::this_grid();
  __shared__ uint4 xb_words;
  if (threadIdx_x_raw() == 0) xb_words = make_uint4(0u, 0u, 0u, 0u);
  __syncthreads();
  XcdBarrier xb = xcd_barrier_post(p.BAR, (volatile LAS unsigned*)&xb_words);
  for (int ph = pb; ph < pe; ++ph) {
    if (ph > pb) { if (ph == pb + 1) grid.sync(); else xcd_barrier(xb); }
#if PROBE == 6
    if (ph >= 1 && ph < NPHASES - 1 && ((ph - 1) % PH_PER_LAYER) == 4) {
      const int l = (ph - 1) / PH_PER_LAYER;
      mixer_phase(p, l, smem, l, 1);
      xcd_barrier(xb);
      mixer_phase(p, l, smem, l, 1);
      xcd_barrier(xb);
      mixer_phase(p, l, smem, l, 2);
      continue;
    }
#endif
    run_phase(p, ph, smem);
  }
}

extern "C" void kernel_launch(void* const* d_in, const int* in_sizes, int n_in, void* d_out, int out_size, void* d_ws,
                              size_t ws_size, hipStream_t stream) {
  static int grid_blocks = 0;
  if (grid_blocks == 0) {
    int dev = 0, cus = 0, per_cu = 0;
    hipGetDevice(&dev);
    hipDeviceGetAttribute(&cus, hipDeviceAttributeMultiprocessorCount, dev);
    hipFuncSetAttribute((const void*)mega, hipFuncAttributeMaxDynamicSharedMemorySize, LDS_BYTES);
    hipOccupancyMaxActiveBlocksPerMultiprocessor(&per_cu, (const void*)mega, 256, LDS_BYTES);
    if (per_cu < 1) per_cu = 1;
    if (per_cu > 2) per_cu = 2;
    grid_blocks = cus * per_cu;
    fprintf(stderr, "mega: cus %d per_cu %d grid %d\n", cus, per_cu, grid_blocks);
  }
  P p{};
  const float** ins = (const float**)&p;
  for (int i = 0; i < 33; ++i) ins[i] = (const float*)d_in[i];
  char* w = (char*)d_ws;
  size_t off = 0;
  auto take = [&](size_t bytes) { char* r = w + off; off += (bytes + 255) & ~(size_t)255; return r; };
  p.XL = (float*)d_out;
  p.XC = (float*)take((size_t)NB * CTX * D * 4);
  p.MOD = (float*)take((size_t)DEPTH * 5 * 6144 * 4);
  p.ROPE = (float*)take((size_t)SEQ * 32 * 4);
  p.INVN = (float*)take((size_t)NR * 8 * 4);
  p.CTR = (unsigned*)take(256);
  p.BAR = (unsigned*)take((size_t)XCD_BAR_WORDS * 4);
  p.HLO = (h16*)take((size_t)(NR / 64) * 1920 * 2);
  p.HHI = (h16*)take((size_t)(NR / 64) * 1920 * 2);
  p.H = (h16*)take((size_t)NR * D * 2);
  p.Z = (h16*)take((size_t)NR * ZW * 2);
  p.WIN = (h16*)take((size_t)NIN * D * 2);
  p.UQ = (h16*)take((size_t)768 * 384 * 2);
  p.UKV = (h16*)take((size_t)1024 * 256 * 2);
  p.WB = (h16*)take((size_t)3 * D * 512 * 2);
  p.WO = (h16*)take((size_t)D * D * 2);
  p.WUP = (h16*)take((size_t)2 * 512 * 64 * 2);
  p.AUP = (h16*)take((size_t)2 * 512 * 64 * 2);
  p.GUP = (h16*)take((size_t)512 * 128 * 2);
  p.LW = (h16*)take((size_t)2 * NR * 512 * 2);
  p.AA = (h16*)take((size_t)2 * NR * 512 * 2);
  p.W1T = p.LW;
  p.W2T = p.LW + (size_t)DFF * D;
  p.G = (h16*)take((size_t)NR * 512 * 2);
  p.Y2 = (h16*)take((size_t)2 * NR * 512 * 2);
  p.Q = (h16*)take((size_t)NR * 768 * 2);
  p.K = (h16*)take((size_t)NR * 768 * 2);
  p.M = p.Q;
  p.VT = (h16*)take((size_t)NR * 512 * 2);
  p.YA = p.Z + 1056;
  p.QIN = (unsigned short*)take((size_t)2 * NR * 256 * 2);
  p.KIN = (unsigned short*)take((size_t)2 * NR * 256 * 2);
  p.DEC = (float*)take((size_t)32 * 68 * 64 * 4);
  p.OFB = (h16*)take((size_t)2 * NR * 512 * 2);
  if (off > ws_size || n_in != 33) { fprintf(stderr, "mega: workspace too small (%zu > %zu) or n_in %d\n", off, ws_size, n_in); return; }
  (void)hipMemsetAsync(p.BAR, 0, (size_t)XCD_BAR_WORDS * 4, stream);
  int pb = 0, pe = NPHASES;
  void* args[] = {&p, &pb, &pe};
  hipError_t e = hipLaunchCooperativeKernel((const void*)mega, dim3(grid_blocks), dim3(256), args, LDS_BYTES, stream);
  if (e != hipSuccess) fprintf(stderr, "mega: cooperative launch failed: %s (grid %d)\n", hipGetErrorString(e), grid_blocks);
}
```

Baseline: 13.05 ms.

## Add register-prefetched double-buffered GEMM and compute workspace offsets at compile time

Adds a gemm_deep routine that prefetches global tiles into registers two k-steps ahead and ping-pongs two LDS buffers. It replaces gemm_main in the input-projection, branch-merge, residual and MLP GEMMs, aiming to hide global load latency behind MFMA work. It also swaps the many workspace pointers in the kernel parameter struct for compile-time offsets from one base pointer. That shrinks the kernel argument block and lets the compiler fold addresses. The deeper prefetch holds more registers live, which may reduce occupancy.

```diff
diff --git a/kernel.hip b/kernel.hip
--- a/kernel.hip
+++ b/kernel.hip
@@ -28,16 +28,76 @@
 constexpr int TSTEPS = SB + 1;
 constexpr int NCHUNK = (TSTEPS + 15) / 16;
 
+constexpr size_t al256(size_t x) { return (x + 255) & ~(size_t)255; }
+constexpr size_t OFF_XC = 0;
+constexpr size_t OFF_MOD = OFF_XC + al256((size_t)NB * CTX * D * 4);
+constexpr size_t OFF_ROPE = OFF_MOD + al256((size_t)DEPTH * 5 * 6144 * 4);
+constexpr size_t OFF_INVN = OFF_ROPE + al256((size_t)SEQ * 32 * 4);
+constexpr size_t OFF_CTR = OFF_INVN + al256((size_t)NR * 8 * 4);
+constexpr size_t OFF_BAR = OFF_CTR + al256(256);
+constexpr size_t OFF_HLO = OFF_BAR + al256((size_t)3456 * 4);
+constexpr size_t OFF_HHI = OFF_HLO + al256((size_t)(NR / 64) * 1920 * 2);
+constexpr size_t OFF_H = OFF_HHI + al256((size_t)(NR / 64) * 1920 * 2);
+constexpr size_t OFF_Z = OFF_H + al256((size_t)NR * D * 2);
+constexpr size_t OFF_WIN = OFF_Z + al256((size_t)NR * ZW * 2);
+constexpr size_t OFF_UQ = OFF_WIN + al256((size_t)NIN * D * 2);
+constexpr size_t OFF_UKV = OFF_UQ + al256((size_t)768 * 384 * 2);
+constexpr size_t OFF_WB = OFF_UKV + al256((size_t)1024 * 256 * 2);
+constexpr size_t OFF_WO = OFF_WB + al256((size_t)3 * D * 512 * 2);
+constexpr size_t OFF_WUP = OFF_WO + al256((size_t)D * D * 2);
+constexpr size_t OFF_AUP = OFF_WUP + al256((size_t)2 * 512 * 64 * 2);
+constexpr size_t OFF_GUP = OFF_AUP + al256((size_t)2 * 512 * 64 * 2);
+constexpr size_t OFF_LW = OFF_GUP + al256((size_t)512 * 128 * 2);
+constexpr size_t OFF_AA = OFF_LW + al256((size_t)2 * NR * 512 * 2);
+constexpr size_t OFF_G = OFF_AA + al256((size_t)2 * NR * 512 * 2);
+constexpr size_t OFF_Y2 = OFF_G + al256((size_t)NR * 512 * 2);
+constexpr size_t OFF_Q = OFF_Y2 + al256((size_t)2 * NR * 512 * 2);
+constexpr size_t OFF_K = OFF_Q + al256((size_t)NR * 768 * 2);
+constexpr size_t OFF_VT = OFF_K + al256((size_t)NR * 768 * 2);
+constexpr size_t OFF_QIN = OFF_VT + al256((size_t)NR * 512 * 2);
+constexpr size_t OFF_KIN = OFF_QIN + al256((size_t)2 * NR * 256 * 2);
+constexpr size_t OFF_DEC = OFF_KIN + al256((size_t)2 * NR * 256 * 2);
+constexpr size_t OFF_OFB = OFF_DEC + al256((size_t)32 * 68 * 64 * 4);
+constexpr size_t WS_TOTAL = OFF_OFB + al256((size_t)2 * NR * 512 * 2);
 struct P {
   const float *x, *c, *ctx, *c_ctx, *ada_w, *ada_b, *w_in, *gk_up, *gk_b, *gla_ng, *qn_g, *kvn_g, *w_uq, *w_ukv,
       *mu, *w0, *w_up, *a0, *a_up, *g_up, *k_k, *k_a, *r_k, *rln_g, *rln_b, *w_branch, *w_out, *ln1_g, *ln1_b,
       *w1, *w2, *ln2_g, *ln2_b;
-  float *XL, *XC, *MOD, *ROPE, *INVN;
-  unsigned* CTR;
-  unsigned* BAR;
-  h16 *HLO, *HHI, *H, *Z, *WIN, *UQ, *UKV, *WB, *WO, *WUP, *AUP, *GUP, *LW, *AA, *G, *Y2, *Q, *K, *VT, *YA, *OFB, *W1T, *W2T, *M;
-  unsigned short *QIN, *KIN;
-  float* DEC;
+  float* XL;
+  char* ws;
+  DEVI float* XC() const { return (float*)(ws + OFF_XC); }
+  DEVI float* MOD() const { return (float*)(ws + OFF_MOD); }
+  DEVI float* ROPE() const { return (float*)(ws + OFF_ROPE); }
+  DEVI float* INVN() const { return (float*)(ws + OFF_INVN); }
+  DEVI unsigned* CTR() const { return (unsigned*)(ws + OFF_CTR); }
+  DEVI unsigned* BAR() const { return (unsigned*)(ws + OFF_BAR); }
+  DEVI h16* HLO() const { return (h16*)(ws + OFF_HLO); }
+  DEVI h16* HHI() const { return (h16*)(ws + OFF_HHI); }
+  DEVI h16* H() const { return (h16*)(ws + OFF_H); }
+  DEVI h16* Z() const { return (h16*)(ws + OFF_Z); }
+  DEVI h16* WIN() const { return (h16*)(ws + OFF_WIN); }
+  DEVI h16* UQ() const { return (h16*)(ws + OFF_UQ); }
+  DEVI h16* UKV() const { return (h16*)(ws + OFF_UKV); }
+  DEVI h16* WB() const { return (h16*)(ws + OFF_WB); }
+  DEVI h16* WO() const { return (h16*)(ws + OFF_WO); }
+  DEVI h16* WUP() const { return (h16*)(ws + OFF_WUP); }
+  DEVI h16* AUP() const { return (h16*)(ws + OFF_AUP); }
+  DEVI h16* GUP() const { return (h16*)(ws + OFF_GUP); }
+  DEVI h16* LW() const { return (h16*)(ws + OFF_LW); }
+  DEVI h16* AA() const { return (h16*)(ws + OFF_AA); }
+  DEVI h16* G() const { return (h16*)(ws + OFF_G); }
+  DEVI h16* Y2() const { return (h16*)(ws + OFF_Y2); }
+  DEVI h16* Q() const { return (h16*)(ws + OFF_Q); }
+  DEVI h16* K() const { return (h16*)(ws + OFF_K); }
+  DEVI h16* VT() const { return (h16*)(ws + OFF_VT); }
+  DEVI unsigned short* QIN() const { return (unsigned short*)(ws + OFF_QIN); }
+  DEVI unsigned short* KIN() const { return (unsigned short*)(ws + OFF_KIN); }
+  DEVI float* DEC() const { return (float*)(ws + OFF_DEC); }
+  DEVI h16* OFB() const { return (h16*)(ws + OFF_OFB); }
+  DEVI h16* W1T() const { return (h16*)(ws + OFF_LW); }
+  DEVI h16* W2T() const { return (h16*)(ws + OFF_LW + (size_t)DFF * D * 2); }
+  DEVI h16* M() const { return (h16*)(ws + OFF_Q); }
+  DEVI h16* YA() const { return (h16*)(ws + OFF_Z + 1056 * 2); }
 };
 
 DEVI int tidx() { int t = threadIdx_x_raw(); asm volatile("" : "+v"(t)); return t; }
@@ -64,7 +124,7 @@
 }
 DEVI float* xrow(const P& p, int r) {
   int b = r / SB, s = r - b * SB;
-  return s < CTX ? p.XC + (size_t)(b * CTX + s) * D : p.XL + (size_t)(b * SEQ + s - CTX) * D;
+  return s < CTX ? p.XC() + (size_t)(b * CTX + s) * D : p.XL + (size_t)(b * SEQ + s - CTX) * D;
 }
 DEVI int maprow(int dir, int b, int n) {
   if (dir == 0) return b * SB + n;
@@ -161,7 +221,7 @@
     for (int i = tid; i < 320; i += 256) {
       int g = i >> 6, c2 = i & 63;
       float s = red[(0 * 5 + g) * 64 + c2] + red[(1 * 5 + g) * 64 + c2] + red[(2 * 5 + g) * 64 + c2] + red[(3 * 5 + g) * 64 + c2];
-      p.MOD[((size_t)l * 5 + g) * 6144 + n0 + c2] = s + p.ada_b[l * 6144 + n0 + c2];
+      p.MOD()[((size_t)l * 5 + g) * 6144 + n0 + c2] = s + p.ada_b[l * 6144 + n0 + c2];
     }
     __syncthreads();
   }
@@ -170,26 +230,26 @@
     float pos = (float)(j < 8 ? (s >> 6) : (s & 63));
     float inv = exp2f(-(float)(j & 7) * (13.287712379549449f / 8.f));
     float ang = pos * inv;
-    p.ROPE[s * 32 + j] = cosf(ang);
-    p.ROPE[s * 32 + 16 + j] = sinf(ang);
-  }
-  if (blockIdx.x == 0 && tid < 64) p.CTR[tid] = 0;
+    p.ROPE()[s * 32 + j] = cosf(ang);
+    p.ROPE()[s * 32 + 16 + j] = sinf(ang);
+  }
+  if (blockIdx.x == 0 && tid < 64) p.CTR()[tid] = 0;
 }
 
 struct CE { const float* src; h16* dst; const float* scale; int K, N; };
 DEVI CE get_ce(const P& p, int l, int e) {
   CE c; c.scale = nullptr;
   switch (e) {
-    case 0: c.src = p.w_in + (size_t)l * D * NIN; c.dst = p.WIN; c.K = D; c.N = NIN; break;
-    case 1: c.src = p.w_uq + (size_t)l * 384 * 768; c.dst = p.UQ; c.K = 384; c.N = 768; c.scale = p.qn_g + l * 384; break;
-    case 2: c.src = p.w_ukv + (size_t)l * 256 * 1024; c.dst = p.UKV; c.K = 256; c.N = 1024; c.scale = p.kvn_g + l * 256; break;
-    case 3: case 4: case 5: c.src = p.w_branch + ((size_t)l * 3 + (e - 3)) * 512 * D; c.dst = p.WB + (size_t)(e - 3) * D * 512; c.K = 512; c.N = D; break;
-    case 6: c.src = p.w_out + (size_t)l * D * D; c.dst = p.WO; c.K = D; c.N = D; break;
-    case 7: case 8: c.src = p.w_up + ((size_t)l * 2 + (e - 7)) * 64 * 512; c.dst = p.WUP + (size_t)(e - 7) * 512 * 64; c.K = 64; c.N = 512; break;
-    case 9: case 10: c.src = p.a_up + ((size_t)l * 2 + (e - 9)) * 64 * 512; c.dst = p.AUP + (size_t)(e - 9) * 512 * 64; c.K = 64; c.N = 512; break;
-    case 11: c.src = p.g_up + (size_t)l * 128 * 512; c.dst = p.GUP; c.K = 128; c.N = 512; break;
-    case 12: c.src = p.w1 + (size_t)l * D * DFF; c.dst = p.W1T; c.K = D; c.N = DFF; break;
-    default: c.src = p.w2 + (size_t)l * DFF * D; c.dst = p.W2T; c.K = DFF; c.N = D; break;
+    case 0: c.src = p.w_in + (size_t)l * D * NIN; c.dst = p.WIN(); c.K = D; c.N = NIN; break;
+    case 1: c.src = p.w_uq + (size_t)l * 384 * 768; c.dst = p.UQ(); c.K = 384; c.N = 768; c.scale = p.qn_g + l * 384; break;
+    case 2: c.src = p.w_ukv + (size_t)l * 256 * 1024; c.dst = p.UKV(); c.K = 256; c.N = 1024; c.scale = p.kvn_g + l * 256; break;
+    case 3: case 4: case 5: c.src = p.w_branch + ((size_t)l * 3 + (e - 3)) * 512 * D; c.dst = p.WB() + (size_t)(e - 3) * D * 512; c.K = 512; c.N = D; break;
+    case 6: c.src = p.w_out + (size_t)l * D * D; c.dst = p.WO(); c.K = D; c.N = D; break;
+    case 7: case 8: c.src = p.w_up + ((size_t)l * 2 + (e - 7)) * 64 * 512; c.dst = p.WUP() + (size_t)(e - 7) * 512 * 64; c.K = 64; c.N = 512; break;
+    case 9: case 10: c.src = p.a_up + ((size_t)l * 2 + (e - 9)) * 64 * 512; c.dst = p.AUP() + (size_t)(e - 9) * 512 * 64; c.K = 64; c.N = 512; break;
+    case 11: c.src = p.g_up + (size_t)l * 128 * 512; c.dst = p.GUP(); c.K = 128; c.N = 512; break;
+    case 12: c.src = p.w1 + (size_t)l * D * DFF; c.dst = p.W1T(); c.K = D; c.N = DFF; break;
+    default: c.src = p.w2 + (size_t)l * DFF * D; c.dst = p.W2T(); c.K = DFF; c.N = D; break;
   }
   return c;
 }
@@ -273,7 +333,7 @@
 #pragma unroll
     for (int i = 0; i < 4; ++i) *(float4*)(xr + i * 256 + lane * 4) = v[i];
     if (which == 2) continue;
-    const float* shf = p.MOD + ((size_t)l * 5 + g) * 6144 + (which == 0 ? 0 : 3) * D;
+    const float* shf = p.MOD() + ((size_t)l * 5 + g) * 6144 + (which == 0 ? 0 : 3) * D;
     const float* scl = shf + D;
     float sm = 0;
 #pragma unroll
@@ -286,7 +346,7 @@
       sq += v[i].x * v[i].x + v[i].y * v[i].y + v[i].z * v[i].z + v[i].w * v[i].w;
     }
     float rs = rsqrtf(wsum(sq) * (1.f / D) + 1e-6f);
-    h16* hr = p.H + (size_t)r * D;
+    h16* hr = p.H() + (size_t)r * D;
 #pragma unroll
     for (int i = 0; i < 4; ++i) {
       float4 s4 = *(const float4*)(shf + i * 256 + lane * 4), c4 = *(const float4*)(scl + i * 256 + lane * 4);
@@ -369,6 +429,74 @@
     __syncthreads();
   }
 }
+template <int NI = 2>
+DEVI void gemm_deep(const h16* __restrict__ A, int lda, const h16* __restrict__ Bt, int ldb, int K, int m0, int n0, int nmax,
+                    char* smem, f32x16 (&acc)[2][NI]) {
+  h16* As = (h16*)smem;
+  h16* Bs = As + 2 * 128 * GLD;
+  const int tid = tidx(), lane = tid & 63, wv = tid >> 6;
+  const int wm = wv >> 1, wn = wv & 1, l31 = lane & 31, hh = lane >> 5;
+  const int lrow = tid >> 3, lkc = (tid & 7) * 8;
+  uint4 pa0, pa1, pa2, pa3, pb0, pb1, pb2, pb3;
+  uint4 qa0, qa1, qa2, qa3, qb0, qb1, qb2, qb3;
+  const h16* Ap = A + (size_t)(m0 + lrow) * lda + lkc;
+  const int KT = K >> 6;
+  const uint4 zz = make_uint4(0, 0, 0, 0);
+  const h16* Bq0 = Bt + (size_t)min(n0 + lrow, nmax - 1) * ldb + lkc;
+  const h16* Bq1 = Bt + (size_t)min(n0 + lrow + 32, nmax - 1) * ldb + lkc;
+  const h16* Bq2 = Bt + (size_t)min(n0 + lrow + 64, nmax - 1) * ldb + lkc;
+  const h16* Bq3 = Bt + (size_t)min(n0 + lrow + 96, nmax - 1) * ldb + lkc;
+#define GLOAD(S, kt_)                                                                   \
+  {                                                                                     \
+    const h16* ap_ = Ap + (kt_) * 64;                                                   \
+    S##a0 = *(const uint4*)(ap_); S##a1 = *(const uint4*)(ap_ + (size_t)32 * lda);      \
+    S##a2 = *(const uint4*)(ap_ + (size_t)64 * lda); S##a3 = *(const uint4*)(ap_ + (size_t)96 * lda); \
+    S##b0 = *(const uint4*)(Bq0 + (kt_) * 64); S##b1 = *(const uint4*)(Bq1 + (kt_) * 64); \
+    if (NI == 2) { S##b2 = *(const uint4*)(Bq2 + (kt_) * 64); S##b3 = *(const uint4*)(Bq3 + (kt_) * 64); } \
+  }
+#define LSTORE(S, buf_)                                                                 \
+  {                                                                                     \
+    h16* ad = As + (buf_) * 128 * GLD + lrow * GLD + lkc;                               \
+    h16* bd = Bs + (buf_) * 128 * GLD + lrow * GLD + lkc;                               \
+    *(uint4*)(ad) = S##a0; *(uint4*)(ad + 32 * GLD) = S##a1; *(uint4*)(ad + 64 * GLD) = S##a2; *(uint4*)(ad + 96 * GLD) = S##a3; \
+    *(uint4*)(bd) = S##b0; *(uint4*)(bd + 32 * GLD) = S##b1;                            \
+    if (NI == 2) { *(uint4*)(bd + 64 * GLD) = S##b2; *(uint4*)(bd + 96 * GLD) = S##b3; } \
+  }
+#define COMPUTE(buf_)                                                                                              \
+  {                                                                                                                \
+    const h16* as = As + (buf_) * 128 * GLD + (wm * 64 + l31) * GLD + hh * 8;                                      \
+    const h16* bs = Bs + (buf_) * 128 * GLD + (wn * 32 * NI + l31) * GLD + hh * 8;                                 \
+    _Pragma("unroll") for (int ks = 0; ks < 4; ++ks) {                                                             \
+      h16x8 a0 = *(const h16x8*)(as + ks * 16), a1 = *(const h16x8*)(as + 32 * GLD + ks * 16);                     \
+      _Pragma("unroll") for (int ni = 0; ni < NI; ++ni) {                                                          \
+        h16x8 b0 = *(const h16x8*)(bs + ni * 32 * GLD + ks * 16);                                                  \
+        acc[0][ni] = __builtin_amdgcn_mfma_f32_32x32x16_f16(b0, a0, acc[0][ni], 0, 0, 0);                          \
+        acc[1][ni] = __builtin_amdgcn_mfma_f32_32x32x16_f16(b0, a1, acc[1][ni], 0, 0, 0);                          \
+      }                                                                                                            \
+    }                                                                                                              \
+  }
+  pb2 = zz; pb3 = zz; qb2 = zz; qb3 = zz;
+  GLOAD(p, 0);
+  GLOAD(q, 1);
+  LSTORE(p, 0);
+  if (KT > 2) GLOAD(p, 2);
+  __syncthreads();
+  for (int kt = 0; kt < KT; kt += 2) {
+    COMPUTE(0);
+    if (kt + 1 < KT) LSTORE(q, 1);
+    if (kt + 3 < KT) GLOAD(q, kt + 3);
+    __syncthreads();
+    if (kt + 1 < KT) {
+      COMPUTE(1);
+      if (kt + 2 < KT) LSTORE(p, 0);
+      if (kt + 4 < KT) GLOAD(p, kt + 4);
+      __syncthreads();
+    }
+  }
+#undef GLOAD
+#undef LSTORE
+#undef COMPUTE
+}
 DEVI void zero_acc(f32x16 (&acc)[2][2]) {
 #pragma unroll
   for (int i = 0; i < 2; ++i)
@@ -396,13 +524,13 @@
   for (int job = blockIdx.x; job < MT * NT; job += gridDim.x) {
     int nt = job / MT, mt = job - nt * MT;
     f32x16 acc[2][2]; zero_acc(acc);
-    gemm_main<false>(p.H, D, p.WIN, D, D, mt * 128, nt * 128, ZW, smem, acc, nullptr);
+    gemm_deep<2>(p.H(), D, p.WIN(), D, D, mt * 128, nt * 128, ZW, smem, acc);
     epi_quads(acc, mt * 128, nt * 128, [&](int m, int n, float v0, float v1, float v2, float v3) {
       if (n < ZW) {
-        st4h(p.Z + (size_t)m * ZW + n, v0, v1, v2, v3);
+        st4h(p.Z() + (size_t)m * ZW + n, v0, v1, v2, v3);
         if (n >= ZRW) {
-          if ((m & 63) == 0) st4h(p.HLO + (size_t)(m >> 6) * 1920 + n - ZRW, v0, v1, v2, v3);
-          if ((m & 63) == 63) st4h(p.HHI + (size_t)(m >> 6) * 1920 + n - ZRW, v0, v1, v2, v3);
+          if ((m & 63) == 0) st4h(p.HLO() + (size_t)(m >> 6) * 1920 + n - ZRW, v0, v1, v2, v3);
+          if ((m & 63) == 63) st4h(p.HHI() + (size_t)(m >> 6) * 1920 + n - ZRW, v0, v1, v2, v3);
         }
       }
     });
@@ -423,9 +551,9 @@
     for (int c = tid; c < 66 * cpr; c += 256) {
       int row = c / cpr, ch = (c - row * cpr) * 8;
       uint4 v = make_uint4(0, 0, 0, 0);
-      if (row == 0) { if (!first) v = *(const uint4*)(p.HHI + (size_t)(j - 1) * 1920 + c0 + ch); }
-      else if (row == 65) { if (!last) v = *(const uint4*)(p.HLO + (size_t)(j + 1) * 1920 + c0 + ch); }
-      else v = *(const uint4*)(p.Z + (size_t)(r0 + row - 1) * ZW + ZRW + c0 + ch);
+      if (row == 0) { if (!first) v = *(const uint4*)(p.HHI() + (size_t)(j - 1) * 1920 + c0 + ch); }
+      else if (row == 65) { if (!last) v = *(const uint4*)(p.HLO() + (size_t)(j + 1) * 1920 + c0 + ch); }
+      else v = *(const uint4*)(p.Z() + (size_t)(r0 + row - 1) * ZW + ZRW + c0 + ch);
       *(uint4*)(raw + row * 264 + ch) = v;
     }
     __syncthreads();
@@ -435,7 +563,7 @@
       const bool isk = (col >= 512 && col < 1024);
       const float kkp = isk ? p.k_k[l * 512 + col - 512] : 0.f;
       float prev = (float)raw[tid], cur = (float)raw[264 + tid];
-      h16* zc = p.Z + (size_t)r0 * ZW + ZRW + col;
+      h16* zc = p.Z() + (size_t)r0 * ZW + ZRW + col;
       for (int t = 0; t < 64; ++t) {
         float nxt = (float)raw[(t + 2) * 264 + tid];
         float o = cur + mup * (prev - cur) + mun * (nxt - cur);
@@ -446,7 +574,7 @@
         if (isk) {
           float q = o * kkp;
           float ss = wsum(q * q);
-          if (lane == 0) p.INVN[(size_t)(r0 + t) * 8 + ((col - 512) >> 6)] = rsqrtf(ss + 1e-12f);
+          if (lane == 0) p.INVN()[(size_t)(r0 + t) * 8 + ((col - 512) >> 6)] = rsqrtf(ss + 1e-12f);
         }
         prev = cur; cur = nxt;
       }
@@ -462,7 +590,7 @@
   f32x16 acc[2][2]; zero_acc(acc);
   if (job < MT * 6) {
     int nt = job / MT, mt = job - nt * MT;
-    gemm_main<true>(p.Z + ZMLA, ZW, p.UQ, 384, 384, mt * 128, nt * 128, 768, smem, acc, rowsq);
+    gemm_main<true>(p.Z() + ZMLA, ZW, p.UQ(), 384, 384, mt * 128, nt * 128, 768, smem, acc, rowsq);
     const int m0 = mt * 128, n0 = nt * 128;
     const int lane = tid & 63, wv = tid >> 6, wm = wv >> 1, wn = wv & 1, l31 = lane & 31, hh = lane >> 5;
     const float qs = 0.10206207261596575f * 1.4426950408889634f;
@@ -472,11 +600,11 @@
       const float sc = rsqrtf(rowsq[ml] * (1.f / 384.f) + 1e-6f) * qs;
       const int sp = m % SB;
       const bool lat = sp >= CTX;
-      const float* rp = p.ROPE + (size_t)(lat ? sp - CTX : 0) * 32;
+      const float* rp = p.ROPE() + (size_t)(lat ? sp - CTX : 0) * 32;
 #pragma unroll
       for (int ni = 0; ni < 2; ++ni) {
         const int nb = n0 + wn * 64 + ni * 32;
-        h16* qd = p.Q + (size_t)m * 768 + nb;
+        h16* qd = p.Q() + (size_t)m * 768 + nb;
         const bool ropet = (nb % 96) == 64;
         if (ropet && lat) {
 #pragma unroll
@@ -502,14 +630,14 @@
   } else {
     int j2 = job - MT * 6;
     int nt = j2 / MT, mt = j2 - nt * MT;
-    gemm_main<true>(p.Z + ZMLA + 384, ZW, p.UKV, 256, 256, mt * 128, nt * 128, 1024, smem, acc, rowsq);
+    gemm_main<true>(p.Z() + ZMLA + 384, ZW, p.UKV(), 256, 256, mt * 128, nt * 128, 1024, smem, acc, rowsq);
     const int m0 = mt * 128;
     epi_quads(acc, m0, 0, [&](int m, int n, float v0, float v1, float v2, float v3) {
       const float sc = rsqrtf(rowsq[m - m0] * (1.f / 256.f) + 1e-6f);
-      if (n < 64) st4h(p.K + (size_t)m * 768 + nt * 96 + n, v0 * sc, v1 * sc, v2 * sc, v3 * sc);
+      if (n < 64) st4h(p.K() + (size_t)m * 768 + nt * 96 + n, v0 * sc, v1 * sc, v2 * sc, v3 * sc);
       else {
         int b = m / SB, s = m - b * SB;
-        h16* vt = p.VT + ((size_t)(b * 8 + nt) * 64 + (n - 64)) * SB + s;
+        h16* vt = p.VT() + ((size_t)(b * 8 + nt) * 64 + (n - 64)) * SB + s;
         vt[0] = (h16)(v0 * sc); vt[SB] = (h16)(v1 * sc); vt[2 * SB] = (h16)(v2 * sc); vt[3 * SB] = (h16)(v3 * sc);
       }
     });
@@ -517,11 +645,11 @@
       int row = tid >> 1, sub = tid & 1;
       int m = m0 + row;
       int sp = m % SB;
-      const h16* kr = p.Z + (size_t)m * ZW + ZMLA + 640 + sub * 8;
+      const h16* kr = p.Z() + (size_t)m * ZW + ZMLA + 640 + sub * 8;
       h16x8 x1 = *(const h16x8*)kr, x2 = *(const h16x8*)(kr + 16);
-      h16* kd = p.K + (size_t)m * 768 + nt * 96 + 64 + sub * 8;
+      h16* kd = p.K() + (size_t)m * 768 + nt * 96 + 64 + sub * 8;
       if (sp >= CTX) {
-        const float* rp = p.ROPE + (size_t)(sp - CTX) * 32 + sub * 8;
+        const float* rp = p.ROPE() + (size_t)(sp - CTX) * 32 + sub * 8;
         h16x8 o1, o2;
 #pragma unroll
         for (int i = 0; i < 8; ++i) {
@@ -541,9 +669,9 @@
   f32x16 acc[2][2]; zero_acc(acc);
   if (mat < 2) {
     const int dir = mat;
-    gemm_main<false>(p.Z + ZRW + 1536 + dir * 64, ZW, p.WUP + (size_t)dir * 512 * 64, 64, 64, mt * 128, nt * 128, 512, smem, acc, nullptr);
+    gemm_main<false>(p.Z() + ZRW + 1536 + dir * 64, ZW, p.WUP() + (size_t)dir * 512 * 64, 64, 64, mt * 128, nt * 128, 512, smem, acc, nullptr);
     const float* w0 = p.w0 + ((size_t)l * 2 + dir) * 512;
-    h16* dst = p.LW + (size_t)dir * NR * 512;
+    h16* dst = p.LW() + (size_t)dir * NR * 512;
     epi_quads(acc, mt * 128, nt * 128, [&](int m, int n, float v0, float v1, float v2, float v3) {
       float4 b = *(const float4*)(w0 + n);
       const float e = 0.6065306597126334f;
@@ -551,17 +679,17 @@
     });
   } else if (mat < 4) {
     const int dir = mat - 2;
-    gemm_main<false>(p.Z + ZRW + 1664 + dir * 64, ZW, p.AUP + (size_t)dir * 512 * 64, 64, 64, mt * 128, nt * 128, 512, smem, acc, nullptr);
+    gemm_main<false>(p.Z() + ZRW + 1664 + dir * 64, ZW, p.AUP() + (size_t)dir * 512 * 64, 64, 64, mt * 128, nt * 128, 512, smem, acc, nullptr);
     const float* a0 = p.a0 + ((size_t)l * 2 + dir) * 512;
-    h16* dst = p.AA + (size_t)dir * NR * 512;
+    h16* dst = p.AA() + (size_t)dir * NR * 512;
     epi_quads(acc, mt * 128, nt * 128, [&](int m, int n, float v0, float v1, float v2, float v3) {
       float4 b = *(const float4*)(a0 + n);
       st4h(dst + (size_t)m * 512 + n, sigm(v0 + b.x), sigm(v1 + b.y), sigm(v2 + b.z), sigm(v3 + b.w));
     });
   } else {
-    gemm_main<false>(p.Z + ZRW + 1792, ZW, p.GUP, 128, 128, mt * 128, nt * 128, 512, smem, acc, nullptr);
+    gemm_main<false>(p.Z() + ZRW + 1792, ZW, p.GUP(), 128, 128, mt * 128, nt * 128, 512, smem, acc, nullptr);
     epi_quads(acc, mt * 128, nt * 128, [&](int m, int n, float v0, float v1, float v2, float v3) {
-      st4h(p.G + (size_t)m * 512 + n, v0, v1, v2, v3);
+      st4h(p.G() + (size_t)m * 512 + n, v0, v1, v2, v3);
     });
   }
 }
@@ -574,11 +702,11 @@
   if (job < 1024) { b = job >> 8; h = (job >> 5) & 7; q0 = b * SB + CTX + (job & 31) * 128; nk = SB; }
   else { int j = job - 1024; b = j >> 4; h = (j >> 1) & 7; q0 = b * SB + (j & 1) * 128; nk = CTX; }
   const int NKT = nk >> 6;
-  const h16* Kg = p.K + (size_t)(b * SB) * 768 + h * 96;
-  const h16* Vg = p.VT + (size_t)(b * 8 + h) * 64 * SB;
+  const h16* Kg = p.K() + (size_t)(b * SB) * 768 + h * 96;
+  const h16* Vg = p.VT() + (size_t)(b * 8 + h) * 64 * SB;
   h16x8 qf[6];
   {
-    const h16* qp = p.Q + (size_t)(q0 + wv * 32 + l31) * 768 + h * 96 + hh * 8;
+    const h16* qp = p.Q() + (size_t)(q0 + wv * 32 + l31) * 768 + h * 96 + hh * 8;
 #pragma unroll
     for (int ds = 0; ds < 6; ++ds) qf[ds] = *(const h16x8*)(qp + ds * 16);
   }
@@ -665,7 +793,7 @@
   }
   const float ltot = lsum + __shfl_xor(lsum, 32);
   const float inv = 1.f / ltot;
-  h16* yo = p.Z + (size_t)(q0 + wv * 32 + l31) * ZW + ZMLA + h * 64 + 4 * hh;
+  h16* yo = p.Z() + (size_t)(q0 + wv * 32 + l31) * ZW + ZMLA + h * 64 + 4 * hh;
 #pragma unroll
   for (int g = 0; g < 4; ++g) {
     st4h(yo + 8 * g, o0[4 * g] * inv, o0[4 * g + 1] * inv, o0[4 * g + 2] * inv, o0[4 * g + 3] * inv);
@@ -690,9 +818,9 @@
     const int st = lt >> 3, c8 = (lt & 7) * 8;
     const float4 kkA = *(const float4*)(p.k_k + l * 512 + h * 64 + c8), kkB = *(const float4*)(p.k_k + l * 512 + h * 64 + c8 + 4);
     const float4 kaA = *(const float4*)(p.k_a + l * 512 + h * 64 + c8), kaB = *(const float4*)(p.k_a + l * 512 + h * 64 + c8 + 4);
-    const h16* LWd = p.LW + (size_t)dir * NR * 512 + h * 64 + c8;
-    const h16* AAd = p.AA + (size_t)dir * NR * 512 + h * 64 + c8;
-    const h16* Zr = p.Z + ZRW + h * 64 + c8;
+    const h16* LWd = p.LW() + (size_t)dir * NR * 512 + h * 64 + c8;
+    const h16* AAd = p.AA() + (size_t)dir * NR * 512 + h * 64 + c8;
+    const h16* Zr = p.Z() + ZRW + h * 64 + c8;
     auto lload = [&](int ci, LSet& g) {
       const uint4 z = make_uint4(0, 0, 0, 0);
       g.lw = z; g.a = z; g.k = z; g.v = z; g.r = z; g.inv = 0.f; g.yoff = -1;
@@ -704,7 +832,7 @@
         g.a = *(const uint4*)(AAd + (size_t)row * 512);
         g.k = *(const uint4*)(Zr + (size_t)row * ZW + 512);
         g.v = *(const uint4*)(Zr + (size_t)row * ZW + 1024);
-        g.inv = p.INVN[(size_t)row * 8 + h];
+        g.inv = p.INVN()[(size_t)row * 8 + h];
       }
       if (n >= 1 && n <= SB) {
         const int row = maprow(dir, b, n - 1);
@@ -759,7 +887,7 @@
 #pragma unroll
     for (int i = 0; i < 8; ++i) S[i] = (f2){0.f, 0.f};
     uint4 sh0 = make_uint4(0, 0, 0, 0), sh1 = make_uint4(0, 0, 0, 0);
-    h16* ybase = p.Y2 + (size_t)dir * NR * 512 + h * 64 + rg * 16 + c;
+    h16* ybase = p.Y2() + (size_t)dir * NR * 512 + h * 64 + rg * 16 + c;
     __builtin_amdgcn_s_setprio(3);
     __syncthreads();
     for (int ci = 0; ci < NCHUNK; ++ci) {
@@ -820,7 +948,7 @@
   uint4 q0, q1, k0, k1;
   {
     const int row = maprow(dir, b, ci * 64 + ri);
-    const h16* zr = p.Z + (size_t)row * ZW;
+    const h16* zr = p.Z() + (size_t)row * ZW;
     q0 = *(const uint4*)(zr + h * 64 + dq * 16); q1 = *(const uint4*)(zr + h * 64 + dq * 16 + 8);
     k0 = *(const uint4*)(zr + 256 + h * 64 + dq * 16); k1 = *(const uint4*)(zr + 256 + h * 64 + dq * 16 + 8);
     uint4 g0 = *(const uint4*)(zr + 1024 + dir * 16), g1 = *(const uint4*)(zr + 1024 + dir * 16 + 8);
@@ -891,11 +1019,11 @@
       qp[j] = f2bf(qi[ri2 * 65 + dq2 * 16 + 2 * j]) | (f2bf(qi[ri2 * 65 + dq2 * 16 + 2 * j + 1]) << 16);
       kp[j] = f2bf(ki[ri2 * 65 + dq2 * 16 + 2 * j]) | (f2bf(ki[ri2 * 65 + dq2 * 16 + 2 * j + 1]) << 16);
     }
-    unsigned short* qd = p.QIN + ((size_t)dir * NR + row) * 256 + h * 64 + dq2 * 16;
-    unsigned short* kd = p.KIN + ((size_t)dir * NR + row) * 256 + h * 64 + dq2 * 16;
+    unsigned short* qd = p.QIN() + ((size_t)dir * NR + row) * 256 + h * 64 + dq2 * 16;
+    unsigned short* kd = p.KIN() + ((size_t)dir * NR + row) * 256 + h * 64 + dq2 * 16;
     *(uint4*)qd = make_uint4(qp[0], qp[1], qp[2], qp[3]); *(uint4*)(qd + 8) = make_uint4(qp[4], qp[5], qp[6], qp[7]);
     *(uint4*)kd = make_uint4(kp[0], kp[1], kp[2], kp[3]); *(uint4*)(kd + 8) = make_uint4(kp[4], kp[5], kp[6], kp[7]);
-    if (tid < 64) p.DEC[((size_t)chain * 68 + ci) * 64 + tid] = __expf(tot[tid] + tot[64 + tid] + tot[128 + tid] + tot[192 + tid]);
+    if (tid < 64) p.DEC()[((size_t)chain * 68 + ci) * 64 + tid] = __expf(tot[tid] + tot[64 + tid] + tot[128 + tid] + tot[192 + tid]);
   }
   const int ti = tid >> 4, tj = tid & 15;
   {
@@ -923,11 +1051,11 @@
   }
   const int ri = tid >> 2, dq = tid & 3;
   const int vrow = maprow(dir, b, ci * 64 + ri);
-  h16* Od = p.OFB + (size_t)dir * NR * 512 + h * 128;
+  h16* Od = p.OFB() + (size_t)dir * NR * 512 + h * 128;
 #pragma unroll 1
   for (int half = 0; half < 2; ++half) {
     {
-      const h16* zv = p.Z + (size_t)vrow * ZW + 512 + h * 128 + half * 64 + dq * 16;
+      const h16* zv = p.Z() + (size_t)vrow * ZW + 512 + h * 128 + half * 64 + dq * 16;
       h16x8 v0 = *(const h16x8*)zv, v1 = *(const h16x8*)(zv + 8);
 #pragma unroll
       for (int j = 0; j < 8; ++j) { vs[ri * 65 + dq * 16 + j] = (float)v0[j]; vs[ri * 65 + dq * 16 + 8 + j] = (float)v1[j]; }
@@ -969,16 +1097,16 @@
   for (int i = tid; i < 64 * 33; i += 256) Ss[i] = 0.f;
   const int ri = tid >> 2, dq = tid & 3;
   const int t2 = tid >> 3, tj = tid & 7;
-  h16* Od = p.OFB + (size_t)dir * NR * 512 + h * 128 + dvs * 32;
-  const unsigned short* Qg = p.QIN + (size_t)dir * NR * 256 + h * 64 + dq * 16;
-  const unsigned short* Kg = p.KIN + (size_t)dir * NR * 256 + h * 64 + dq * 16;
-  const float* Dg = p.DEC + (size_t)chain * 68 * 64 + 2 * t2;
+  h16* Od = p.OFB() + (size_t)dir * NR * 512 + h * 128 + dvs * 32;
+  const unsigned short* Qg = p.QIN() + (size_t)dir * NR * 256 + h * 64 + dq * 16;
+  const unsigned short* Kg = p.KIN() + (size_t)dir * NR * 256 + h * 64 + dq * 16;
+  const float* Dg = p.DEC() + (size_t)chain * 68 * 64 + 2 * t2;
   uint4 gq0, gq1, gk0, gk1, gv; uint2 goa, gob; float gd0, gd1;
   auto pre = [&](int ci) {
     const int row = maprow(dir, b, ci * 64 + ri);
     gq0 = *(const uint4*)(Qg + (size_t)row * 256); gq1 = *(const uint4*)(Qg + (size_t)row * 256 + 8);
     gk0 = *(const uint4*)(Kg + (size_t)row * 256); gk1 = *(const uint4*)(Kg + (size_t)row * 256 + 8);
-    gv = *(const uint4*)(p.Z + (size_t)row * ZW + 512 + h * 128 + dvs * 32 + dq * 8);
+    gv = *(const uint4*)(p.Z() + (size_t)row * ZW + 512 + h * 128 + dvs * 32 + dq * 8);
     const int rowa = maprow(dir, b, ci * 64 + 2 * t2), rowb = maprow(dir, b, ci * 64 + 2 * t2 + 1);
     goa = *(const uint2*)(Od + (size_t)rowa * 512 + 4 * tj); gob = *(const uint2*)(Od + (size_t)rowb * 512 + 4 * tj);
     gd0 = Dg[ci * 64]; gd1 = Dg[ci * 64 + 1];
@@ -1053,7 +1181,7 @@
   if (mode == 1) return;
   const int njobs = (l < DEPTH - 1) ? 1024 + 64 : 1024;
   while (true) {
-    if (tidx() == 0) sjob = (int)atomicAdd(p.CTR + cslot, 1u);
+    if (tidx() == 0) sjob = (int)atomicAdd(p.CTR() + cslot, 1u);
     __syncthreads();
     const int j = sjob;
     __syncthreads();
@@ -1068,11 +1196,11 @@
   const int c8 = lane * 8;
   for (int r = wid; r < NR; r += nw) {
     {
-      h16* zr = p.Z + (size_t)r * ZW + ZRW + c8;
-      h16x8 yf = *(const h16x8*)(p.Y2 + (size_t)r * 512 + c8), yb = *(const h16x8*)(p.Y2 + (size_t)(NR + r) * 512 + c8);
+      h16* zr = p.Z() + (size_t)r * ZW + ZRW + c8;
+      h16x8 yf = *(const h16x8*)(p.Y2() + (size_t)r * 512 + c8), yb = *(const h16x8*)(p.Y2() + (size_t)(NR + r) * 512 + c8);
       h16x8 rr = *(const h16x8*)zr, kk = *(const h16x8*)(zr + 512), vv = *(const h16x8*)(zr + 1024);
-      h16x8 af = *(const h16x8*)(p.AA + (size_t)r * 512 + c8), ab = *(const h16x8*)(p.AA + (size_t)(NR + r) * 512 + c8);
-      h16x8 gg = *(const h16x8*)(p.G + (size_t)r * 512 + c8);
+      h16x8 af = *(const h16x8*)(p.AA() + (size_t)r * 512 + c8), ab = *(const h16x8*)(p.AA() + (size_t)(NR + r) * 512 + c8);
+      h16x8 gg = *(const h16x8*)(p.G() + (size_t)r * 512 + c8);
       float y[8], sm = 0.f;
 #pragma unroll
       for (int i = 0; i < 8; ++i) { y[i] = (float)yf[i] + (float)yb[i]; sm += y[i]; }
@@ -1100,8 +1228,8 @@
       *(uint4*)zr = u;
     }
     {
-      h16x8 of = *(const h16x8*)(p.OFB + (size_t)r * 512 + c8), ob = *(const h16x8*)(p.OFB + (size_t)(NR + r) * 512 + c8);
-      h16x8 og = *(const h16x8*)(p.Z + (size_t)r * ZW + 1056 + c8);
+      h16x8 of = *(const h16x8*)(p.OFB() + (size_t)r * 512 + c8), ob = *(const h16x8*)(p.OFB() + (size_t)(NR + r) * 512 + c8);
+      h16x8 og = *(const h16x8*)(p.Z() + (size_t)r * ZW + 1056 + c8);
       float o[8], sq = 0.f;
 #pragma unroll
       for (int i = 0; i < 8; ++i) { o[i] = (float)of[i] + (float)ob[i]; sq += o[i] * o[i]; }
@@ -1111,7 +1239,7 @@
 #pragma unroll
       for (int i = 0; i < 8; ++i) { const float g = (float)og[i]; o[i] = o[i] * rs * ng[i] * (g * sigm(g)); }
       uint4 u; u.x = pk2n(o[0], o[1]); u.y = pk2n(o[2], o[3]); u.z = pk2n(o[4], o[5]); u.w = pk2n(o[6], o[7]);
-      *(uint4*)(p.YA + (size_t)r * ZW + c8) = u;
+      *(uint4*)(p.YA() + (size_t)r * ZW + c8) = u;
     }
   }
 }
@@ -1129,20 +1257,20 @@
       for (int r = 0; r < 16; ++r) out[a][r] = 0.f;
 #pragma unroll 1
     for (int br = 0; br < 3; ++br) {
-      const h16* Y = br == 0 ? p.YA : (br == 1 ? p.Z + ZMLA : p.Z + ZRW);
+      const h16* Y = br == 0 ? p.YA() : (br == 1 ? p.Z() + ZMLA : p.Z() + ZRW);
       const int ldy = ZW;
       f32x16 acc[2][1];
 #pragma unroll
       for (int a = 0; a < 2; ++a)
 #pragma unroll
         for (int r = 0; r < 16; ++r) acc[a][0][r] = 0.f;
-      gemm_main<false, 1>(Y, ldy, p.WB + (size_t)br * D * 512, 512, 512, mt * 128, nt * 64, D, smem, acc, nullptr);
+      gemm_deep<1>(Y, ldy, p.WB() + (size_t)br * D * 512, 512, 512, mt * 128, nt * 64, D, smem, acc);
       float u[2][16];
 #pragma unroll
       for (int a = 0; a < 2; ++a)
 #pragma unroll
         for (int r = 0; r < 16; ++r) { u[a][r] = acc[a][0][r]; acc[a][0][r] = 0.f; }
-      gemm_main<false, 1>(p.H, D, p.WIN + (size_t)(ZW + br * D) * D, D, D, mt * 128, nt * 64, D, smem, acc, nullptr);
+      gemm_deep<1>(p.H(), D, p.WIN() + (size_t)(ZW + br * D) * D, D, D, mt * 128, nt * 64, D, smem, acc);
 #pragma unroll
       for (int a = 0; a < 2; ++a)
 #pragma unroll
@@ -1152,7 +1280,7 @@
     for (int a = 0; a < 2; ++a)
 #pragma unroll
       for (int g = 0; g < 4; ++g)
-        st4h(p.M + (size_t)(mt * 128 + wm * 64 + a * 32 + l31) * D + nt * 64 + wn * 32 + 8 * g + 4 * hh, out[a][4 * g], out[a][4 * g + 1],
+        st4h(p.M() + (size_t)(mt * 128 + wm * 64 + a * 32 + l31) * D + nt * 64 + wn * 32 + 8 * g + 4 * hh, out[a][4 * g], out[a][4 * g + 1],
              out[a][4 * g + 2], out[a][4 * g + 3]);
   }
 }
@@ -1163,11 +1291,11 @@
   for (int job = blockIdx.x; job < MT * NT; job += gridDim.x) {
     int nt = job / MT, mt = job - nt * MT;
     f32x16 acc[2][2]; zero_acc(acc);
-    gemm_main<false>(A, K, Bt, K, K, mt * 128, nt * 128, D, smem, acc, nullptr);
+    gemm_deep<2>(A, K, Bt, K, K, mt * 128, nt * 128, D, smem, acc);
     epi_quads(acc, mt * 128, nt * 128, [&](int m, int n, float v0, float v1, float v2, float v3) {
       int b = m / SB, s = m - b * SB;
       int g = s < CTX ? 4 : b;
-      float4 gt = *(const float4*)(p.MOD + ((size_t)l * 5 + g) * 6144 + gate_idx * D + n);
+      float4 gt = *(const float4*)(p.MOD() + ((size_t)l * 5 + g) * 6144 + gate_idx * D + n);
       float* xp = xrow(p, m) + n;
       float4 xv = *(float4*)xp;
       xv.x = alpha * xv.x + gt.x * v0; xv.y = alpha * xv.y + gt.y * v1; xv.z = alpha * xv.z + gt.z * v2; xv.w = alpha * xv.w + gt.w * v3;
@@ -1177,11 +1305,11 @@
 }
 DEVI void mlp1_phase(const P& p, char* smem) {
   constexpr int MT = NR / 128, NT = DFF / 128;
-  h16* HID = p.Z;
+  h16* HID = p.Z();
   for (int job = blockIdx.x; job < MT * NT; job += gridDim.x) {
     int nt = job / MT, mt = job - nt * MT;
     f32x16 acc[2][2]; zero_acc(acc);
-    gemm_main<false>(p.H, D, p.W1T, D, D, mt * 128, nt * 128, DFF, smem, acc, nullptr);
+    gemm_deep<2>(p.H(), D, p.W1T(), D, D, mt * 128, nt * 128, DFF, smem, acc);
     epi_quads(acc, mt * 128, nt * 128, [&](int m, int n, float v0, float v1, float v2, float v3) {
       v0 = fmaxf(v0, 0.f); v1 = fmaxf(v1, 0.f); v2 = fmaxf(v2, 0.f); v3 = fmaxf(v3, 0.f);
       st4h(HID + (size_t)m * DFF + n, v0 * v0, v1 * v1, v2 * v2, v3 * v3);
@@ -1224,14 +1352,14 @@
       break;
     case 5: post_phase(p, l); break;
     case 6: merge_phase(p, smem); conv_phase(p, l, 12, 14, smem); break;
-    case 7: resid_gemm_phase(p, l, p.M, D, p.WO, 2, smem); break;
+    case 7: resid_gemm_phase(p, l, p.M(), D, p.WO(), 2, smem); break;
     case 8: ln_phase(p, l, 1); break;
     case 9: mlp1_phase(p, smem);
 #if PROBE == 2
       mlp1_phase(p, smem);
 #endif
       break;
-    default: resid_gemm_phase(p, l, p.Z, DFF, p.W2T, 5, smem); break;
+    default: resid_gemm_phase(p, l, p.Z(), DFF, p.W2T(), 5, smem); break;
   }
 }
 
@@ -1241,7 +1369,7 @@
   __shared__ uint4 xb_words;
   if (threadIdx_x_raw() == 0) xb_words = make_uint4(0u, 0u, 0u, 0u);
   __syncthreads();
-  XcdBarrier xb = xcd_barrier_post(p.BAR, (volatile LAS unsigned*)&xb_words);
+  XcdBarrier xb = xcd_barrier_post(p.BAR(), (volatile LAS unsigned*)&xb_words);
   for (int ph = pb; ph < pe; ++ph) {
     if (ph > pb) { if (ph == pb + 1) grid.sync(); else xcd_barrier(xb); }
 #if PROBE == 6
@@ -1276,45 +1404,11 @@
   P p{};
   const float** ins = (const float**)&p;
   for (int i = 0; i < 33; ++i) ins[i] = (const float*)d_in[i];
-  char* w = (char*)d_ws;
-  size_t off = 0;
-  auto take = [&](size_t bytes) { char* r = w + off; off += (bytes + 255) & ~(size_t)255; return r; };
   p.XL = (float*)d_out;
-  p.XC = (float*)take((size_t)NB * CTX * D * 4);
-  p.MOD = (float*)take((size_t)DEPTH * 5 * 6144 * 4);
-  p.ROPE = (float*)take((size_t)SEQ * 32 * 4);
-  p.INVN = (float*)take((size_t)NR * 8 * 4);
-  p.CTR = (unsigned*)take(256);
-  p.BAR = (unsigned*)take((size_t)XCD_BAR_WORDS * 4);
-  p.HLO = (h16*)take((size_t)(NR / 64) * 1920 * 2);
-  p.HHI = (h16*)take((size_t)(NR / 64) * 1920 * 2);
-  p.H = (h16*)take((size_t)NR * D * 2);
-  p.Z = (h16*)take((size_t)NR * ZW * 2);
-  p.WIN = (h16*)take((size_t)NIN * D * 2);
-  p.UQ = (h16*)take((size_t)768 * 384 * 2);
-  p.UKV = (h16*)take((size_t)1024 * 256 * 2);
-  p.WB = (h16*)take((size_t)3 * D * 512 * 2);
-  p.WO = (h16*)take((size_t)D * D * 2);
-  p.WUP = (h16*)take((size_t)2 * 512 * 64 * 2);
-  p.AUP = (h16*)take((size_t)2 * 512 * 64 * 2);
-  p.GUP = (h16*)take((size_t)512 * 128 * 2);
-  p.LW = (h16*)take((size_t)2 * NR * 512 * 2);
-  p.AA = (h16*)take((size_t)2 * NR * 512 * 2);
-  p.W1T = p.LW;
-  p.W2T = p.LW + (size_t)DFF * D;
-  p.G = (h16*)take((size_t)NR * 512 * 2);
-  p.Y2 = (h16*)take((size_t)2 * NR * 512 * 2);
-  p.Q = (h16*)take((size_t)NR * 768 * 2);
-  p.K = (h16*)take((size_t)NR * 768 * 2);
-  p.M = p.Q;
-  p.VT = (h16*)take((size_t)NR * 512 * 2);
-  p.YA = p.Z + 1056;
-  p.QIN = (unsigned short*)take((size_t)2 * NR * 256 * 2);
-  p.KIN = (unsigned short*)take((size_t)2 * NR * 256 * 2);
-  p.DEC = (float*)take((size_t)32 * 68 * 64 * 4);
-  p.OFB = (h16*)take((size_t)2 * NR * 512 * 2);
+  p.ws = (char*)d_ws;
+  const size_t off = WS_TOTAL;
   if (off > ws_size || n_in != 33) { fprintf(stderr, "mega: workspace too small (%zu > %zu) or n_in %d\n", off, ws_size, n_in); return; }
-  (void)hipMemsetAsync(p.BAR, 0, (size_t)XCD_BAR_WORDS * 4, stream);
+  (void)hipMemsetAsync((char*)d_ws + OFF_BAR, 0, (size_t)XCD_BAR_WORDS * 4, stream);
   int pb = 0, pe = NPHASES;
   void* args[] = {&p, &pb, &pe};
   hipError_t e = hipLaunchCooperativeKernel((const void*)mega, dim3(grid_blocks), dim3(256), args, LDS_BYTES, stream);
```

Measured after the change: 10.69 ms. -18.1%, faster.
